# Kernel optimization log

Measured on AMD Instinct MI355X. Metric: run time of the kernel, lower is better.

## Reference

```python
"""Two layers of a hybrid diffusion / flow-matching backbone serving two request groups with the same weights.

Layer 0 (even): RMSNorm + adaLN, then one combined input projection whose columns feed
  mixer A (bidirectional HGRN2 gated linear recurrence, 8 heads, 128x128 state per head and direction) and
  mixer B (chunked gMLP spatial gating, 4 head groups, 128x128 position mixing per group);
  the outputs are concatenated into one output projection; gated residual add.
Layer 1 (odd): RMSNorm + adaLN, then mixer C (FNet-style real 2-D DFT over (positions, channels)
  in 4 channel groups) followed by a linear map; gated residual add.
Every layer: RMSNorm + adaLN, gated ConvFFN (depthwise width-3 centred conv between up-projection
  and SiLU gating); gated residual add. One final RMSNorm.

Group (i), context pass: x_prompt (BATCH, SEQ, D_MODEL) modulated by c_ctx (D_MODEL,); context
  tokens read only context tokens; HGRN2 scans start from zero state.
Group (ii), denoising step: x_sample (DEC_BATCH, DEC_SEQ, D_MODEL) on a grid of width GRID_W,
  modulated by c (DEC_BATCH, D_MODEL); each HGRN2 direction starts from the cached final context
  state of that direction, state_l0_hgrn (DEC_BATCH, 2, A_HEADS, A_DK, A_DV) (axis 1 = forward/backward).

Returns (y_prompt, y_sample, state_l0_hgrn_new):
  y_prompt          (BATCH, SEQ, D_MODEL)
  y_sample          (DEC_BATCH, DEC_SEQ, D_MODEL)
  state_l0_hgrn_new (BATCH, 2, A_HEADS, A_DK, A_DV)  final context scan states of layer 0, [fwd, bwd]
"""
import jax, jax.numpy as jnp
from jax import lax

D_MODEL = 2048
BATCH = 16
SEQ = 256
DEPTH = 2
DEC_BATCH = 8
DEC_SEQ = 1024

GRID_W = 64
A_WIDTH = 1024
A_HEADS = 8
A_DK = A_WIDTH // A_HEADS
A_DV = A_WIDTH // A_HEADS
B_WIDTH = 1024
B_GROUPS = 4
B_CHUNK = 128
C_GROUPS = 4
SCAN_CHUNK = 64
D_FF = 5632
CONV_W = 3
N_HGRN_LAYERS = (DEPTH + 1) // 2
IN_WIDTH_0 = 5 * A_WIDTH + 2 * B_WIDTH
IN_SPLITS = (A_WIDTH, 2 * A_WIDTH, 3 * A_WIDTH, 4 * A_WIDTH, 5 * A_WIDTH, 5 * A_WIDTH + B_WIDTH)
EPS = 1e-6


def _rmsnorm(x, g):
    xf = x.astype(jnp.float32)
    y = xf * lax.rsqrt(jnp.mean(xf * xf, axis=-1, keepdims=True) + EPS)
    return (y * g.astype(jnp.float32)).astype(x.dtype)


def _gla_scan(q, k, v, logf, s0):
    bsz, n, h, _ = q.shape
    dv = v.shape[-1]
    nc = n // SCAN_CHUNK

    def blocks(t):
        return t.reshape(bsz, nc, SCAN_CHUNK, h, t.shape[-1]).transpose(1, 0, 3, 2, 4)

    q, k, v, logf = blocks(q), blocks(k), blocks(v), blocks(logf)
    b = jnp.cumsum(logf, axis=3)
    mid = SCAN_CHUNK // 2
    ref = b[:, :, :, mid - 1:mid, :]
    b_last = b[:, :, :, -1:, :]
    scores = jnp.einsum('nbhik,nbhjk->nbhij', q * jnp.exp(b - ref), k * jnp.exp(ref - b))
    lower = jnp.tril(jnp.ones((SCAN_CHUNK, SCAN_CHUNK), dtype=bool))
    scores = jnp.where(lower, scores, 0.0)
    o_intra = jnp.einsum('nbhij,nbhjv->nbhiv', scores, v)
    q_in = q * jnp.exp(b)
    k_out = k * jnp.exp(b_last - b)
    decay = jnp.exp(b_last[:, :, :, 0, :])

    def step(S, xs):
        qc, kc, vc, dc = xs
        o = jnp.einsum('bhik,bhkv->bhiv', qc, S)
        S = dc[..., None] * S + jnp.einsum('bhjk,bhjv->bhkv', kc, vc)
        return S, o

    s_final, o_inter = lax.scan(step, s0, (q_in, k_out, v, decay))
    o = (o_intra + o_inter).transpose(1, 0, 3, 2, 4).reshape(bsz, n, h, dv)
    return o, s_final


def _mixers_ab(h, w_in, lb_f, lb_b, gnorm, vnorm, ws, bs, w_out, s0):
    bsz, n, _ = h.shape
    f32 = jnp.float32
    proj = h @ w_in
    qa, fzf, fzb, ia, ga, ub, vb = jnp.split(proj, IN_SPLITS, axis=-1)

    def heads(t):
        return t.astype(f32).reshape(bsz, n, A_HEADS, -1)

    q = heads(jax.nn.silu(qa)) * (A_DK ** -0.5)
    v = heads(ia)

    def gates(fz, lb):
        lbh = lb.reshape(A_HEADS, A_DK)
        f = lbh + (1.0 - lbh) * jax.nn.sigmoid(heads(fz))
        return 1.0 - f, jnp.log(f)

    k_f, lf_f = gates(fzf, lb_f)
    k_b, lf_b = gates(fzb, lb_b)
    s0 = s0.astype(f32)
    o_fwd, s_fwd = _gla_scan(q, k_f, v, lf_f, s0[:, 0])
    o_rev, s_bwd = _gla_scan(jnp.flip(q, 1), jnp.flip(k_b, 1), jnp.flip(v, 1), jnp.flip(lf_b, 1), s0[:, 1])
    o_rec = _rmsnorm(o_fwd + jnp.flip(o_rev, 1), gnorm)
    out_a = (o_rec.reshape(bsz, n, A_WIDTH) * jax.nn.silu(ga.astype(f32))).astype(h.dtype)

    u = jax.nn.gelu(ub)
    vv = jax.nn.gelu(vb)
    nck = n // B_CHUNK
    cg = B_WIDTH // B_GROUPS
    vv = _rmsnorm(vv.reshape(bsz, nck, B_CHUNK, B_GROUPS, cg), vnorm.reshape(B_GROUPS, cg))
    mixed = jnp.einsum('gpq,bnqgc->bnpgc', ws, vv) + bs.T[:, :, None]
    out_b = u * mixed.reshape(bsz, n, B_WIDTH)

    out = jnp.concatenate([out_a, out_b], axis=-1) @ w_out
    return out, jnp.stack([s_fwd, s_bwd], axis=1)


def _fourier_mix(h):
    bsz, n, d = h.shape
    hf = h.astype(jnp.float32).reshape(bsz, n, C_GROUPS, d // C_GROUPS)
    return jnp.fft.fftn(hf, axes=(1, 3), norm='ortho').real.reshape(bsz, n, d).astype(h.dtype)


def _conv_ffn(h, w_up, cw, cb, w_down, n_rows):
    bsz, n, _ = h.shape
    up = (h @ w_up).reshape(bsz, n_rows, n // n_rows, 2 * D_FF)
    pad = jnp.pad(up, ((0, 0), (0, 0), (1, 1), (0, 0)))
    conv = pad[:, :, :-2] * cw[0] + pad[:, :, 1:-1] * cw[1] + pad[:, :, 2:] * cw[2] + cb
    gate, val = jnp.split(conv.reshape(bsz, n, 2 * D_FF), 2, axis=-1)
    return (jax.nn.silu(gate) * val) @ w_down


def setup_inputs(seed: int = 0) -> dict:
    key = jax.random.key(seed)
    ks = iter(jax.random.split(key, 48))

    def nrm(shape, scale):
        return scale * jax.random.normal(next(ks), shape, jnp.float32)

    def gain(shape):
        return 1.0 + 0.01 * jax.random.normal(next(ks), shape, jnp.float32)

    d = D_MODEL
    inp = {}
    inp['x_prompt'] = nrm((BATCH, SEQ, d), 1.0)
    inp['x_sample'] = nrm((DEC_BATCH, DEC_SEQ, d), 1.0)
    inp['state_l0_hgrn'] = nrm((DEC_BATCH, 2, A_HEADS, A_DK, A_DV), 0.5)
    inp['c'] = nrm((DEC_BATCH, d), 1.0)
    inp['c_ctx'] = nrm((d,), 1.0)
    inp['mod_w_0'] = nrm((d, 6 * d), 0.5 * d ** -0.5)
    inp['mod_b_0'] = nrm((6 * d,), 0.01)
    inp['norm1_0'] = gain((d,))
    inp['w_in_0'] = nrm((d, IN_WIDTH_0), d ** -0.5)
    inp['hgrn_lb'] = nrm((2, N_HGRN_LAYERS + 1, A_WIDTH), 1.0)
    inp['hgrn_gnorm_0'] = gain((A_DV,))
    inp['gmlp_vnorm_0'] = gain((B_WIDTH,))
    inp['gmlp_ws_0'] = nrm((B_GROUPS, B_CHUNK, B_CHUNK), B_CHUNK ** -0.5)
    inp['gmlp_bs_0'] = nrm((B_GROUPS, B_CHUNK), 0.1)
    inp['w_out_0'] = nrm((A_WIDTH + B_WIDTH, d), (A_WIDTH + B_WIDTH) ** -0.5)
    inp['norm2_0'] = gain((d,))
    inp['ffn_up_0'] = nrm((d, 2 * D_FF), d ** -0.5)
    inp['ffn_conv_w_0'] = nrm((CONV_W, 2 * D_FF), CONV_W ** -0.5)
    inp['ffn_conv_b_0'] = nrm((2 * D_FF,), 0.01)
    inp['ffn_down_0'] = nrm((D_FF, d), D_FF ** -0.5)
    inp['mod_w_1'] = nrm((d, 6 * d), 0.5 * d ** -0.5)
    inp['mod_b_1'] = nrm((6 * d,), 0.01)
    inp['norm1_1'] = gain((d,))
    inp['w_out_1'] = nrm((d, d), d ** -0.5)
    inp['norm2_1'] = gain((d,))
    inp['ffn_up_1'] = nrm((d, 2 * D_FF), d ** -0.5)
    inp['ffn_conv_w_1'] = nrm((CONV_W, 2 * D_FF), CONV_W ** -0.5)
    inp['ffn_conv_b_1'] = nrm((2 * D_FF,), 0.01)
    inp['ffn_down_1'] = nrm((D_FF, d), D_FF ** -0.5)
    inp['final_norm'] = gain((d,))
    return inp


def reference(x_prompt, x_sample, state_l0_hgrn, c, c_ctx,
              mod_w_0, mod_b_0, norm1_0, w_in_0, hgrn_lb, hgrn_gnorm_0, gmlp_vnorm_0, gmlp_ws_0, gmlp_bs_0,
              w_out_0, norm2_0, ffn_up_0, ffn_conv_w_0, ffn_conv_b_0, ffn_down_0,
              mod_w_1, mod_b_1, norm1_1, w_out_1, norm2_1, ffn_up_1, ffn_conv_w_1, ffn_conv_b_1, ffn_down_1,
              final_norm):
    layers = [
        {'mod_w': mod_w_0, 'mod_b': mod_b_0, 'norm1': norm1_0, 'norm2': norm2_0, 'up': ffn_up_0,
         'cw': ffn_conv_w_0, 'cb': ffn_conv_b_0, 'down': ffn_down_0, 'w_in': w_in_0, 'gnorm': hgrn_gnorm_0,
         'vnorm': gmlp_vnorm_0, 'ws': gmlp_ws_0, 'bs': gmlp_bs_0, 'w_out': w_out_0},
        {'mod_w': mod_w_1, 'mod_b': mod_b_1, 'norm1': norm1_1, 'norm2': norm2_1, 'up': ffn_up_1,
         'cw': ffn_conv_w_1, 'cb': ffn_conv_b_1, 'down': ffn_down_1, 'w_out': w_out_1},
    ]
    lb_all = jnp.cumsum(jax.nn.softmax(hgrn_lb.astype(jnp.float32), axis=1), axis=1)

    def run_trunk(x, cond, s0_list, n_rows):
        states = []
        for l in range(DEPTH):
            p = layers[l]
            mod = (jax.nn.silu(cond) @ p['mod_w'] + p['mod_b'])[:, None, :]
            sh1, sc1, g1, sh2, sc2, g2 = jnp.split(mod, 6, axis=-1)
            h = _rmsnorm(x, p['norm1']) * (1.0 + sc1) + sh1
            if l % 2 == 0:
                j = l // 2
                mix, s = _mixers_ab(h, p['w_in'], lb_all[0, j], lb_all[1, j], p['gnorm'], p['vnorm'],
                                    p['ws'], p['bs'], p['w_out'], s0_list[j])
                states.append(s)
            else:
                mix = _fourier_mix(h) @ p['w_out']
            x = x + g1 * mix
            h = _rmsnorm(x, p['norm2']) * (1.0 + sc2) + sh2
            x = x + g2 * _conv_ffn(h, p['up'], p['cw'], p['cb'], p['down'], n_rows)
        return _rmsnorm(x, final_norm), states

    zero_state = jnp.zeros((x_prompt.shape[0], 2, A_HEADS, A_DK, A_DV), jnp.float32)
    y_prompt, ctx_states = run_trunk(x_prompt, c_ctx[None, :], [zero_state] * N_HGRN_LAYERS, 1)
    state_l0_hgrn_new = ctx_states[0].astype(x_prompt.dtype)

    n_rows = x_sample.shape[1] // GRID_W
    y_sample, _ = run_trunk(x_sample, c, [state_l0_hgrn], n_rows)
    return (y_prompt, y_sample, state_l0_hgrn_new)
```

## Files before the change

kernel.hip:

```cpp
#include <hip/hip_runtime.h>
#include <hip/hip_cooperative_groups.h>
#include <cstdio>
#include <cstdint>
namespace cg = cooperative_groups;

#ifndef MK_FUSED
#define MK_FUSED 1
#endif

#define LAS __attribute__((address_space(3)))
typedef unsigned short bf16_t;
typedef short bf16x8 __attribute__((ext_vector_type(8)));
typedef float f32x4 __attribute__((ext_vector_type(4)));
typedef float f32x2 __attribute__((ext_vector_type(2)));
typedef unsigned u32x4 __attribute__((ext_vector_type(4)));
typedef unsigned u32x2 __attribute__((ext_vector_type(2)));

constexpr int D = 2048, T = 12288, TCTX = 4096;
constexpr int DFF = 5632, DFF2 = 11264, INW = 7168, AW = 1024;
constexpr int NPH = 17;
constexpr int NT = 512;

constexpr size_t WS_CTL = 0;
constexpr size_t WS_MOD = 65536;
constexpr size_t WS_WIN = WS_MOD + (size_t)2 * 9 * 12288 * 4;
constexpr size_t WS_WOUT0 = WS_WIN + (size_t)INW * D * 2;
constexpr size_t WS_WUP0 = WS_WOUT0 + (size_t)D * D * 2;
constexpr size_t WS_WDN0 = WS_WUP0 + (size_t)DFF2 * D * 2;
constexpr size_t WS_WOUT1 = WS_WDN0 + (size_t)D * DFF * 2;
constexpr size_t WS_WUP1 = WS_WOUT1 + (size_t)D * D * 2;
constexpr size_t WS_WDN1 = WS_WUP1 + (size_t)DFF2 * D * 2;
constexpr size_t WS_DFTC = WS_WDN1 + (size_t)D * DFF * 2;
constexpr size_t WS_DFT256 = WS_DFTC + (size_t)1024 * 512 * 2;
constexpr size_t WS_DFT1024 = WS_DFT256 + (size_t)256 * 512 * 2;
constexpr size_t WS_H = WS_DFT1024 + (size_t)1024 * 2048 * 2;
constexpr size_t WS_CAT = WS_H + (size_t)T * D * 2;
constexpr size_t WS_R1 = WS_CAT + (size_t)T * D * 2;
constexpr size_t WS_Q = WS_R1;
constexpr size_t WS_V = WS_Q + (size_t)T * AW * 2;
constexpr size_t WS_GA = WS_V + (size_t)T * AW * 2;
constexpr size_t WS_U = WS_GA + (size_t)T * AW * 2;
constexpr size_t WS_VV = WS_U + (size_t)T * AW * 2;
constexpr size_t WS_LF = WS_VV + (size_t)T * AW * 2;
constexpr size_t WS_OF = WS_LF + (size_t)T * 2048 * 4;
constexpr size_t WS_OB = WS_OF + (size_t)T * AW * 4;
constexpr size_t WS_R1_END = WS_OB + (size_t)T * AW * 4;
constexpr size_t WS_ACT = WS_R1;
constexpr size_t WS_PQT = WS_R1;
constexpr size_t WS_END = WS_R1_END;
static_assert(WS_ACT + (size_t)T * DFF * 2 <= WS_R1_END && WS_PQT + (size_t)2048 * 2 * T * 2 <= WS_R1_END, "aliases fit");

constexpr int LDS_BYTES = 147456;
constexpr int LDS_XCH = 131072;
constexpr int LDS_MISC = 131072 + 8192;

__device__ __forceinline__ unsigned f2bf(float f) { unsigned u = __builtin_bit_cast(unsigned, f); return (u + 0x7fffu + ((u >> 16) & 1u)) >> 16; }
__device__ __forceinline__ unsigned pk2(float lo, float hi) { unsigned r; asm("v_cvt_pk_bf16_f32 %0, %1, %2" : "=v"(r) : "v"(lo), "v"(hi)); return r; }
__device__ __forceinline__ float bflo(unsigned w) { return __builtin_bit_cast(float, w << 16); }
__device__ __forceinline__ float bfhi(unsigned w) { return __builtin_bit_cast(float, w & 0xffff0000u); }
__device__ __forceinline__ float bf2f(bf16_t b) { return __builtin_bit_cast(float, (unsigned)b << 16); }
__device__ __forceinline__ float wave_sum(float v) {
#pragma unroll
    for (int o = 1; o < 64; o <<= 1) v += __shfl_xor(v, o);
    return v;
}
__device__ __forceinline__ float fast_sigmoid(float x) { return __builtin_amdgcn_rcpf(1.0f + __expf(-x)); }
__device__ __forceinline__ float silu_f(float x) { return x * fast_sigmoid(x); }
__device__ __forceinline__ float gelu_tanh_f(float x) { const float u = 1.5957691216057308f * (x + 0.044715f * x * x * x); return x * fast_sigmoid(u); }
__device__ __forceinline__ int row_bi(int pm) { return pm < 16 ? 0 : 1 + ((pm - 16) >> 2); }
#define LDS_WAIT() asm volatile("s_waitcnt lgkmcnt(0)" ::: "memory")

namespace pg8 {
constexpr int BM = 256, BK = 64, HALF = 128, HTB = HALF * BK * 2, NXCD = 8, WGM = 8;
__device__ __forceinline__ int lds_byte(int r, int c) { const int st = (r >> 4) * 2 + (c >> 5), rr = r & 15, cc = c & 31, ob = rr * 64 + cc * 2; return st * 1024 + (ob ^ (((ob >> 9) & 1) << 5)); }
__device__ __forceinline__ void stage_rc(int b, int& R, int& C) { const int st = b / 1024, sb = b % 1024, swz = sb ^ (((sb >> 9) & 1) << 5); R = (st >> 1) * 16 + swz / 64; C = (st & 1) * 32 + (swz % 64) / 2; }
__device__ __forceinline__ int perm32(int rho) { const int n = rho >> 4, i = rho & 15; return 8 * (i >> 2) + 4 * n + (i & 3); }
__device__ __forceinline__ int permA_conv(int R) { return 8 * (16 * (R >> 6) + (R & 15)) + ((R >> 4) & 3); }

struct Unit { const char* A; const char* B; int e0, e1, e2, e3; };

__device__ __forceinline__ void tile_order(int L, int nM, int nN, int& pm, int& pn) {
    const int nwg = nM * nN; int wgid = L;
    { const int q = nwg / NXCD, r = nwg % NXCD, xcd = wgid % NXCD, off = wgid / NXCD; wgid = (xcd < r ? xcd * (q + 1) : r * (q + 1) + (xcd - r) * q) + off; }
    const int nig = WGM * nN, gid = wgid / nig, fm = gid * WGM, gsz = (nM - fm) < WGM ? (nM - fm) : WGM;
    pm = fm + ((wgid % nig) % gsz); pn = (wgid % nig) / gsz;
}

template <class Epi, class Sched, bool SP2, int PERMA>
__device__ __forceinline__ void gemm_phase(LAS unsigned char* lds, const int lda, const int ldb, const int nt, const size_t hstepA, const size_t hstepB, const Sched& S, const Epi& E) {
    const int tid = threadIdx.x, wid = __builtin_amdgcn_readfirstlane(tid >> 6), lane = tid & 63, wr = wid >> 2, wc = wid & 3, fr = lane & 15, fq = lane >> 4;
    unsigned voffA[2], voffB[2];
#pragma unroll
    for (int i = 0; i < 2; ++i) { int R, C; stage_rc(tid * 16 + i * 8192, R, C); const int Ra = PERMA ? permA_conv(R) : R; const int Rb = (R & ~31) + perm32(R & 31);
        voffA[i] = (unsigned)(Ra * lda + C) * 2u; voffB[i] = (unsigned)(Rb * ldb + C) * 2u; }
    const size_t kstep = (size_t)(BK * 2);
    const unsigned ldsw = (unsigned)wid * 1024u;
    const int aoff = lds_byte(wr * 64 + fr, fq * 8), boff = lds_byte(wc * 32 + fr, fq * 8);
#define PG8_SA(b, h) (((b) * 2 + (h)) * HTB)
#define PG8_SB(b, h) ((4 + (b) * 2 + (h)) * HTB)
#define PG8_STAGE(bufoff, gbase, voff) do { _Pragma("unroll") for (int _i = 0; _i < 2; ++_i) \
        __builtin_amdgcn_global_load_lds((const unsigned*)((const char*)(gbase) + (voff)[_i]), (LAS unsigned*)(lds + (bufoff) + ldsw + _i * 8192), 16, 0, 0); } while (0)
#define PG8_LDA(dst, b, h) do { _Pragma("unroll") for (int m = 0; m < 4; ++m) _Pragma("unroll") for (int k = 0; k < 2; ++k) dst[m][k] = *(const LAS bf16x8*)(lds + PG8_SA(b, h) + aoff + m * 2048 + k * 1024); } while (0)
#define PG8_LDB(dst, b, h) do { _Pragma("unroll") for (int n = 0; n < 2; ++n) _Pragma("unroll") for (int k = 0; k < 2; ++k) dst[n][k] = *(const LAS bf16x8*)(lds + PG8_SB(b, h) + boff + n * 2048 + k * 1024); } while (0)
#define PG8_MMA(ai, bj, At, Bt) do { __builtin_amdgcn_s_setprio(1); _Pragma("unroll") for (int m = 0; m < 4; ++m) _Pragma("unroll") for (int n = 0; n < 2; ++n) _Pragma("unroll") for (int k = 0; k < 2; ++k) \
        acc[ai][bj][m][n] = __builtin_amdgcn_mfma_f32_16x16x32_bf16(Bt[n][k], At[m][k], acc[ai][bj][m][n], 0, 0, 0); __builtin_amdgcn_s_setprio(0); } while (0)
#define PG8_WAIT_V(n) asm volatile("s_waitcnt vmcnt(" #n ")" ::: "memory")
#define PG8_WAIT_L(n) asm volatile("s_waitcnt lgkmcnt(" #n ")" ::: "memory")
#define PG8_BAR __builtin_amdgcn_s_barrier()
#define PG8_SCHED __builtin_amdgcn_sched_barrier(0)
    Unit cur, nxt; int ui = 0;
    if (!S.next(0, cur)) return;
    f32x4 acc[2][2][4][2];
#pragma unroll
    for (int a = 0; a < 2; ++a)
#pragma unroll
        for (int b = 0; b < 2; ++b)
#pragma unroll
            for (int m = 0; m < 4; ++m)
#pragma unroll
                for (int n = 0; n < 2; ++n) acc[a][b][m][n] = (f32x4){0.f, 0.f, 0.f, 0.f};
    bf16x8 At[4][2], B0[2][2], B1[2][2];
    const char* cA = cur.A; const char* cB = cur.B;
    if constexpr (SP2) {
        PG8_STAGE(PG8_SB(0, 0), cB, voffB); PG8_STAGE(PG8_SB(0, 1), cB + hstepB, voffB); PG8_STAGE(PG8_SA(0, 0), cA, voffA); PG8_STAGE(PG8_SA(0, 1), cA + hstepA, voffA);
        if (wr == 1) PG8_BAR;
        PG8_WAIT_V(2); PG8_BAR;
        PG8_STAGE(PG8_SB(1, 0), cB + kstep, voffB); PG8_STAGE(PG8_SA(1, 0), cA + kstep, voffA); PG8_STAGE(PG8_SB(1, 1), cB + hstepB + kstep, voffB);
        PG8_WAIT_V(6); PG8_BAR;
    } else {
        PG8_STAGE(PG8_SB(0, 0), cB, voffB); PG8_STAGE(PG8_SA(0, 0), cA, voffA); PG8_STAGE(PG8_SB(0, 1), cB + hstepB, voffB); PG8_STAGE(PG8_SA(0, 1), cA + hstepA, voffA);
        if (wr == 1) PG8_BAR;
        PG8_WAIT_V(4); PG8_BAR;
        PG8_STAGE(PG8_SB(1, 0), cB + kstep, voffB); PG8_STAGE(PG8_SA(1, 0), cA + kstep, voffA); PG8_STAGE(PG8_SB(1, 1), cB + hstepB + kstep, voffB);
        PG8_WAIT_V(6); PG8_BAR;
    }
    for (;;) {
        const bool has_next = S.next(ui + 1, nxt);
        const char* nA = has_next ? nxt.A : cA; const char* nB = has_next ? nxt.B : cB;
        for (int t = 0; t < nt; t += 2) {
            const bool last = (t == nt - 2);
            const char* a1 = cA + (size_t)(t + 1) * kstep;
            const char* a2 = last ? nA : cA + (size_t)(t + 2) * kstep; const char* b2 = last ? nB : cB + (size_t)(t + 2) * kstep;
            const char* a3 = a2 + kstep; const char* b3 = b2 + kstep;
            if constexpr (SP2) {
            PG8_LDB(B0, 0, 0); PG8_LDB(B1, 0, 1); PG8_SCHED; PG8_LDA(At, 0, 0); PG8_STAGE(PG8_SA(1, 1), a1 + hstepA, voffA);
            PG8_WAIT_V(8); PG8_WAIT_L(0); PG8_BAR; PG8_MMA(0, 0, At, B0); PG8_MMA(0, 1, At, B1); PG8_BAR; PG8_SCHED;
            PG8_LDA(At, 0, 1); PG8_STAGE(PG8_SB(0, 0), b2, voffB); PG8_STAGE(PG8_SB(0, 1), b2 + hstepB, voffB); PG8_STAGE(PG8_SA(0, 0), a2, voffA);
            PG8_WAIT_V(8); PG8_WAIT_L(0); PG8_BAR; PG8_MMA(1, 0, At, B0); PG8_MMA(1, 1, At, B1); PG8_BAR; PG8_SCHED;
            PG8_LDB(B0, 1, 0); PG8_LDB(B1, 1, 1); PG8_SCHED; PG8_LDA(At, 1, 0); PG8_STAGE(PG8_SA(0, 1), a2 + hstepA, voffA);
            PG8_WAIT_V(8); PG8_WAIT_L(0); PG8_BAR; PG8_MMA(0, 0, At, B0); PG8_MMA(0, 1, At, B1); PG8_BAR; PG8_SCHED;
            PG8_LDA(At, 1, 1); PG8_STAGE(PG8_SB(1, 0), b3, voffB); PG8_STAGE(PG8_SB(1, 1), b3 + hstepB, voffB); PG8_STAGE(PG8_SA(1, 0), a3, voffA);
            PG8_WAIT_V(8); PG8_WAIT_L(0); PG8_BAR; PG8_MMA(1, 0, At, B0); PG8_MMA(1, 1, At, B1); PG8_BAR; PG8_SCHED;
            } else {
            PG8_LDB(B0, 0, 0); PG8_SCHED; PG8_LDA(At, 0, 0); PG8_STAGE(PG8_SA(1, 1), a1 + hstepA, voffA);
            PG8_WAIT_L(8); PG8_BAR; PG8_WAIT_L(0); PG8_MMA(0, 0, At, B0); PG8_BAR; PG8_SCHED;
            PG8_LDB(B1, 0, 1); PG8_STAGE(PG8_SB(0, 0), b2, voffB);
            PG8_BAR; PG8_WAIT_L(0); PG8_MMA(0, 1, At, B1); PG8_BAR;
            PG8_LDA(At, 0, 1); PG8_STAGE(PG8_SA(0, 0), a2, voffA);
            PG8_BAR; PG8_WAIT_L(0); PG8_MMA(1, 0, At, B0); PG8_BAR; PG8_SCHED;
            PG8_STAGE(PG8_SB(0, 1), b2 + hstepB, voffB);
            PG8_WAIT_V(6); PG8_BAR; PG8_MMA(1, 1, At, B1); PG8_BAR;
            PG8_LDB(B0, 1, 0); PG8_SCHED; PG8_LDA(At, 1, 0); PG8_STAGE(PG8_SA(0, 1), a2 + hstepA, voffA);
            PG8_WAIT_L(8); PG8_BAR; PG8_WAIT_L(0); PG8_MMA(0, 0, At, B0); PG8_BAR; PG8_SCHED;
            PG8_LDB(B1, 1, 1); PG8_STAGE(PG8_SB(1, 0), b3, voffB);
            PG8_BAR; PG8_WAIT_L(0); PG8_MMA(0, 1, At, B1); PG8_BAR;
            PG8_LDA(At, 1, 1); PG8_STAGE(PG8_SA(1, 0), a3, voffA);
            PG8_BAR; PG8_WAIT_L(0); PG8_MMA(1, 0, At, B0); PG8_BAR; PG8_SCHED;
            PG8_STAGE(PG8_SB(1, 1), b3 + hstepB, voffB);
            PG8_WAIT_V(6); PG8_BAR; PG8_MMA(1, 1, At, B1); PG8_BAR;
            }
        }
        if (wr == 0) PG8_BAR;
        E(acc, cur, wr, wc, fr, fq);
        if (!has_next) break;
#pragma unroll
        for (int a = 0; a < 2; ++a)
#pragma unroll
            for (int b = 0; b < 2; ++b)
#pragma unroll
                for (int m = 0; m < 4; ++m)
#pragma unroll
                    for (int n = 0; n < 2; ++n) acc[a][b][m][n] = (f32x4){0.f, 0.f, 0.f, 0.f};
        cur = nxt; cA = nA; cB = nB; ++ui;
        if (wr == 1) PG8_BAR;
    }
    PG8_WAIT_V(0);
    PG8_BAR;
#undef PG8_SA
#undef PG8_SB
#undef PG8_STAGE
#undef PG8_LDA
#undef PG8_LDB
#undef PG8_MMA
#undef PG8_WAIT_V
#undef PG8_WAIT_L
#undef PG8_BAR
#undef PG8_SCHED
}
}
using pg8::Unit;
typedef f32x4 Acc[2][2][4][2];

struct SchedDense {
    int nM, nN, G, c; const char* A; const char* B; size_t astep, bstep; int reps;
    __device__ __forceinline__ bool next(int i, Unit& u) const {
        long L = (long)i * G + c; if (L >= (long)reps * nM * nN) return false; L %= (long)nM * nN;
        int pm, pn; pg8::tile_order((int)L, nM, nN, pm, pn);
        u.A = A + (size_t)pm * astep; u.B = B + (size_t)pn * bstep; u.e0 = pm; u.e1 = pn; u.e2 = 0; u.e3 = 0; return true;
    }
};
struct SchedF1 {
    int G, c; const char* A; const char* B;
    __device__ __forceinline__ bool next(int i, Unit& u) const {
        const long L = (long)i * G + c; if (L >= 16 * 48) return false;
        int pmm, pn; pg8::tile_order((int)L, 16, 48, pmm, pn);
        const int g = pmm >> 2, pmd = pmm & 3;
        u.A = A + (size_t)pmd * 256 * 512 * 2; u.B = B + ((size_t)pn * 256 * D + (size_t)g * 512) * 2; u.e0 = pmd; u.e1 = pn; u.e2 = g; u.e3 = 0; return true;
    }
};
struct SchedF2 {
    int G, c, smp; const char* A; const char* B;
    __device__ __forceinline__ bool next(int i, Unit& u) const {
        const long L = (long)i * G + c;
        if (smp) { if (L >= 256) return false; const int l = (int)L, pn2 = l & 1, pm = (l >> 1) & 3, g = (l >> 3) & 3, s = l >> 5;
            u.A = A + (size_t)pm * 256 * 2048 * 2; u.B = B + (((size_t)(g * 512 + pn2 * 256)) * (2 * T) + 2 * (size_t)(TCTX + 1024 * s)) * 2;
            u.e0 = (TCTX + 1024 * s + 256 * pm) >> 8; u.e1 = g * 2 + pn2; u.e2 = 0; u.e3 = 0; return true; }
        if (L >= 128) return false; const int l = (int)L, pn2 = l & 1, g = (l >> 1) & 3, s = l >> 3;
        u.A = A; u.B = B + (((size_t)(g * 512 + pn2 * 256)) * (2 * T) + 2 * (size_t)(256 * s)) * 2;
        u.e0 = s; u.e1 = g * 2 + pn2; u.e2 = 0; u.e3 = 0; return true;
    }
};

struct EpiInProj {
    bf16_t *Q, *V, *GA, *U, *VV; float* LF; const float* lbraw;
    __device__ __forceinline__ void operator()(Acc& acc, const Unit& u, int wr, int wc, int fr, int fq) const {
        const int pm = u.e0, pn = u.e1, seg = pn >> 2;
        const int row0 = pm * 256 + wr * 64 + fr, cs0 = (pn & 3) * 256 + wc * 32 + 8 * fq;
#pragma unroll
        for (int bj = 0; bj < 2; ++bj) {
            const int col = cs0 + bj * 128;
            if (seg == 1 || seg == 2) {
                const float* l0 = lbraw + (seg - 1) * 2048 + col;
                float lb[8];
#pragma unroll
                for (int j = 0; j < 8; ++j) lb[j] = fast_sigmoid(l0[j] - l0[1024 + j]);
#pragma unroll
                for (int ai = 0; ai < 2; ++ai)
#pragma unroll
                    for (int m = 0; m < 4; ++m) {
                        const int row = row0 + ai * 128 + m * 16;
                        f32x4 o0, o1;
#pragma unroll
                        for (int e = 0; e < 4; ++e) { o0[e] = __logf(lb[e] + (1.f - lb[e]) * fast_sigmoid(acc[ai][bj][m][0][e])); o1[e] = __logf(lb[4 + e] + (1.f - lb[4 + e]) * fast_sigmoid(acc[ai][bj][m][1][e])); }
                        float* p = LF + (size_t)row * 2048 + (seg - 1) * 1024 + col;
                        *(f32x4*)p = o0; *(f32x4*)(p + 4) = o1;
                    }
            } else {
                bf16_t* base = seg == 0 ? Q : seg == 3 ? V : seg == 4 ? GA : seg == 5 ? U : VV;
#pragma unroll
                for (int ai = 0; ai < 2; ++ai)
#pragma unroll
                    for (int m = 0; m < 4; ++m) {
                        const int row = row0 + ai * 128 + m * 16;
                        f32x4 v0 = acc[ai][bj][m][0], v1 = acc[ai][bj][m][1];
                        if (seg == 0) {
#pragma unroll
                            for (int e = 0; e < 4; ++e) { v0[e] = silu_f(v0[e]) * 0.08838834764831845f; v1[e] = silu_f(v1[e]) * 0.08838834764831845f; }
                        } else if (seg == 4) {
#pragma unroll
                            for (int e = 0; e < 4; ++e) { v0[e] = silu_f(v0[e]); v1[e] = silu_f(v1[e]); }
                        } else if (seg >= 5) {
#pragma unroll
                            for (int e = 0; e < 4; ++e) { v0[e] = gelu_tanh_f(v0[e]); v1[e] = gelu_tanh_f(v1[e]); }
                        }
                        u32x4 w; w.x = pk2(v0[0], v0[1]); w.y = pk2(v0[2], v0[3]); w.z = pk2(v1[0], v1[1]); w.w = pk2(v1[2], v1[3]);
                        *(u32x4*)(base + (size_t)row * 1024 + col) = w;
                    }
            }
        }
    }
};
struct EpiResid {
    const float* xin0; const float* xin1; float* xout; const float* gate;
    __device__ __forceinline__ void operator()(Acc& acc, const Unit& u, int wr, int wc, int fr, int fq) const {
        const int pm = u.e0, pn = u.e1;
        const int row0 = pm * 256 + wr * 64 + fr, col0 = pn * 256 + wc * 32 + 8 * fq;
        const float* g = gate + (size_t)row_bi(pm) * 12288 + col0;
        const float* xin = pm < 16 ? xin0 : xin1 - (size_t)TCTX * D;
#pragma unroll
        for (int bj = 0; bj < 2; ++bj) {
            const f32x4 g0 = *(const f32x4*)(g + bj * 128), g1 = *(const f32x4*)(g + bj * 128 + 4);
#pragma unroll
            for (int ai = 0; ai < 2; ++ai)
#pragma unroll
                for (int m = 0; m < 4; ++m) {
                    const size_t off = (size_t)(row0 + ai * 128 + m * 16) * D + col0 + bj * 128;
                    const f32x4 x0 = *(const f32x4*)(xin + off), x1 = *(const f32x4*)(xin + off + 4);
                    *(f32x4*)(xout + off) = x0 + g0 * acc[ai][bj][m][0]; *(f32x4*)(xout + off + 4) = x1 + g1 * acc[ai][bj][m][1];
                }
        }
    }
};
__device__ __forceinline__ float dpp_shr1(float src, float old) { return __builtin_bit_cast(float, __builtin_amdgcn_update_dpp(__builtin_bit_cast(int, old), __builtin_bit_cast(int, src), 0x111, 0xf, 0xf, false)); }
__device__ __forceinline__ float dpp_shl1(float src, float old) { return __builtin_bit_cast(float, __builtin_amdgcn_update_dpp(__builtin_bit_cast(int, old), __builtin_bit_cast(int, src), 0x101, 0xf, 0xf, false)); }
struct EpiConv {
    bf16_t* ACT; const float* cw; const float* cb; LAS float* xch;
    __device__ __forceinline__ void operator()(Acc& acc, const Unit& u, int wr, int wc, int fr, int fq) const {
        const int pm = u.e0, pn = u.e1; const bool ctx = pm < 16;
        LAS float* mine = xch + (wr * 4 + wc) * 64; const LAS float* other = xch + ((wr ^ 1) * 4 + wc) * 64;
        if (wr == 0) { if (fr == 15) {
#pragma unroll
            for (int bj = 0; bj < 2; ++bj)
#pragma unroll
                for (int n = 0; n < 2; ++n) *(LAS f32x4*)(mine + ((bj * 2 + n) * 4 + fq) * 4) = acc[1][bj][3][n]; } }
        else { if (fr == 0) {
#pragma unroll
            for (int bj = 0; bj < 2; ++bj)
#pragma unroll
                for (int n = 0; n < 2; ++n) *(LAS f32x4*)(mine + ((bj * 2 + n) * 4 + fq) * 4) = acc[0][bj][0][n]; } }
        LDS_WAIT(); __builtin_amdgcn_s_barrier(); asm volatile("" ::: "memory");
        const bool zl = !ctx && fr == 8, zr = !ctx && fr == 7;
        const int wcol0 = 128 * pn + 32 * wc + 8 * fq;
#pragma unroll
        for (int bj = 0; bj < 2; ++bj)
#pragma unroll
            for (int n = 0; n < 2; ++n) {
                const float* wp = cw + bj * DFF + wcol0 + 4 * n;
                const f32x4 w0 = *(const f32x4*)wp, w1 = *(const f32x4*)(wp + DFF2), w2 = *(const f32x4*)(wp + 2 * DFF2), bb = *(const f32x4*)(cb + bj * DFF + wcol0 + 4 * n);
                f32x4 hv = *(const LAS f32x4*)(other + ((bj * 2 + n) * 4 + fq) * 4); if (!ctx) hv = (f32x4){0.f, 0.f, 0.f, 0.f};
#pragma unroll
                for (int e = 0; e < 4; ++e) {
                    float x[8];
#pragma unroll
                    for (int j = 0; j < 8; ++j) x[j] = acc[j >> 2][bj][j & 3][n][e];
                    float left = dpp_shr1(x[7], wr == 1 ? hv[e] : 0.f);
                    float right = dpp_shl1(x[0], wr == 0 ? hv[e] : 0.f);
                    if (zl) left = 0.f; if (zr) right = 0.f;
#pragma unroll
                    for (int j = 0; j < 8; ++j) {
                        const float xm = j == 0 ? left : x[j - 1], xp = j == 7 ? right : x[j + 1];
                        acc[j >> 2][bj][j & 3][n][e] = w0[e] * xm + w1[e] * x[j] + w2[e] * xp + bb[e];
                    }
                }
            }
#pragma unroll
        for (int ai = 0; ai < 2; ++ai)
#pragma unroll
            for (int m = 0; m < 4; ++m) {
                const int tok = pm * 256 + 8 * (16 * wr + fr) + 4 * ai + m;
                f32x4 o0, o1;
#pragma unroll
                for (int e = 0; e < 4; ++e) { o0[e] = silu_f(acc[ai][0][m][0][e]) * acc[ai][1][m][0][e]; o1[e] = silu_f(acc[ai][0][m][1][e]) * acc[ai][1][m][1][e]; }
                u32x4 w; w.x = pk2(o0[0], o0[1]); w.y = pk2(o0[2], o0[3]); w.z = pk2(o1[0], o1[1]); w.w = pk2(o1[2], o1[3]);
                *(u32x4*)(ACT + (size_t)tok * DFF + wcol0) = w;
            }
    }
};
struct EpiF1 {
    bf16_t* PQT;
    __device__ __forceinline__ void operator()(Acc& acc, const Unit& u, int wr, int wc, int fr, int fq) const {
        const int pmd = u.e0, pn = u.e1, g = u.e2, which = pmd >> 1;
        int sb2, N, n0;
        if (pn < 16) { sb2 = 2 * 256 * pn; N = 256; n0 = 0; } else { const int s = (pn - 16) >> 2; sb2 = 2 * (TCTX + 1024 * s); N = 1024; n0 = ((pn - 16) & 3) * 256; }
        const int c0 = g * 512 + (pmd & 1) * 256 + wr * 64 + fr;
        bf16_t* base = PQT + (size_t)sb2 + which * N + n0 + wc * 32 + 8 * fq;
#pragma unroll
        for (int ai = 0; ai < 2; ++ai)
#pragma unroll
            for (int m = 0; m < 4; ++m) {
                bf16_t* rowp = base + (size_t)(c0 + ai * 128 + m * 16) * (2 * T);
#pragma unroll
                for (int bj = 0; bj < 2; ++bj) { const f32x4 v0 = acc[ai][bj][m][0], v1 = acc[ai][bj][m][1];
                    u32x4 w; w.x = pk2(v0[0], v0[1]); w.y = pk2(v0[2], v0[3]); w.z = pk2(v1[0], v1[1]); w.w = pk2(v1[2], v1[3]);
                    *(u32x4*)(rowp + bj * 128) = w; }
            }
    }
};
struct EpiBf16 {
    bf16_t* O; int ldo;
    __device__ __forceinline__ void operator()(Acc& acc, const Unit& u, int wr, int wc, int fr, int fq) const {
        const int row0 = u.e0 * 256 + wr * 64 + fr, col0 = u.e1 * 256 + wc * 32 + 8 * fq;
#pragma unroll
        for (int ai = 0; ai < 2; ++ai)
#pragma unroll
            for (int m = 0; m < 4; ++m) {
                bf16_t* rowp = O + (size_t)(row0 + ai * 128 + m * 16) * ldo + col0;
#pragma unroll
                for (int bj = 0; bj < 2; ++bj) { const f32x4 v0 = acc[ai][bj][m][0], v1 = acc[ai][bj][m][1];
                    u32x4 w; w.x = pk2(v0[0], v0[1]); w.y = pk2(v0[2], v0[3]); w.z = pk2(v1[0], v1[1]); w.w = pk2(v1[2], v1[3]);
                    *(u32x4*)(rowp + bj * 128) = w; }
            }
    }
};

struct Args { const float* in[30]; float* out; unsigned char* ws; int ph_lo, ph_hi; };

__device__ __forceinline__ void p0_transpose_item(const float* W, int K, int N, bf16_t* WT, LAS float* scr, int item, int lane, int up) {
    const int nblk = N / 32, kb = item / nblk, nb = item % nblk, k0 = 64 * kb, n0 = 32 * nb;
#pragma unroll 8
    for (int i = 0; i < 32; ++i) { const int kk = 2 * i + (lane >> 5); scr[kk * 33 + (lane & 31)] = W[(size_t)(k0 + kk) * N + n0 + (lane & 31)]; }
    LDS_WAIT(); asm volatile("" ::: "memory");
    const int c = lane & 7;
#pragma unroll
    for (int j = 0; j < 4; ++j) { const int n = (lane >> 3) + 8 * j; const LAS float* s = scr + (8 * c) * 33 + n;
        u32x4 o; o.x = pk2(s[0 * 33], s[1 * 33]); o.y = pk2(s[2 * 33], s[3 * 33]); o.z = pk2(s[4 * 33], s[5 * 33]); o.w = pk2(s[6 * 33], s[7 * 33]);
        int nn = n0 + n;
        if (up) { const int bjj = nn >= DFF ? 1 : 0, cgc = nn - bjj * DFF; nn = (cgc >> 7) * 256 + bjj * 128 + (cgc & 127); }
        *(u32x4*)(WT + (size_t)nn * K + k0 + 8 * c) = o; }
    LDS_WAIT(); asm volatile("" ::: "memory");
}
__device__ __forceinline__ void phase_prologue(const Args& a, LAS unsigned char* lds, int vcu, int G) {
    const int tid = threadIdx.x, lane = tid & 63, wave = __builtin_amdgcn_readfirstlane(tid >> 6);
    unsigned char* ws = a.ws;
    __syncthreads();
    if (vcu < 192) {
        const int l = vcu / 96, n0 = (vcu % 96) * 128;
        const float* Wm = a.in[l ? 20 : 5]; const float* bm = a.in[l ? 21 : 6];
        LAS float* S = (LAS float*)lds;
        for (int i = tid; i < 2048 * 9; i += NT) { const int k = i / 9, bi = i % 9; const float cv = bi == 0 ? a.in[4][k] : a.in[3][(bi - 1) * 2048 + k]; S[k * 12 + bi] = silu_f(cv); }
        __syncthreads();
        const int l4 = tid & 31, rg = tid >> 5;
        f32x4 accm[9];
#pragma unroll
        for (int bi = 0; bi < 9; ++bi) accm[bi] = (f32x4){0.f, 0.f, 0.f, 0.f};
#pragma unroll 4
        for (int kk = 0; kk < 128; ++kk) {
            const int k = rg + 16 * kk;
            const f32x4 w = *(const f32x4*)(Wm + (size_t)k * 12288 + n0 + 4 * l4);
            const f32x4 s0 = *(const LAS f32x4*)(S + k * 12), s1 = *(const LAS f32x4*)(S + k * 12 + 4); const float s8 = S[k * 12 + 8];
            accm[0] += s0[0] * w; accm[1] += s0[1] * w; accm[2] += s0[2] * w; accm[3] += s0[3] * w;
            accm[4] += s1[0] * w; accm[5] += s1[1] * w; accm[6] += s1[2] * w; accm[7] += s1[3] * w; accm[8] += s8 * w;
        }
        __syncthreads();
        LAS float* red = (LAS float*)lds;
#pragma unroll
        for (int bi = 0; bi < 9; ++bi) *(LAS f32x4*)(red + (rg * 9 + bi) * 128 + 4 * l4) = accm[bi];
        __syncthreads();
        float* MOD = (float*)(ws + WS_MOD) + (size_t)l * 9 * 12288;
        for (int o = tid; o < 9 * 128; o += NT) { const int bi = o >> 7, n = o & 127; float s = bm[n0 + n];
#pragma unroll
            for (int r = 0; r < 16; ++r) s += red[(r * 9 + bi) * 128 + n];
            MOD[(size_t)bi * 12288 + n0 + n] = s; }
        __syncthreads();
    }
    {
        const int gt = vcu * NT + tid, GT = G * NT;
        bf16_t* DC = (bf16_t*)(ws + WS_DFTC); bf16_t* D256 = (bf16_t*)(ws + WS_DFT256); bf16_t* D1024 = (bf16_t*)(ws + WS_DFT1024);
        for (int i = gt; i < 1024 * 512; i += GT) { const int r = i >> 9, k = i & 511, c = r & 511; const float ang = 2.0f * (float)((c * k) & 511) * (1.0f / 512.0f);
            const float v = (r < 512 ? cospif(ang) : sinpif(ang)) * 0.04419417382415922f; DC[i] = (bf16_t)f2bf(v); }
        for (int i = gt; i < 256 * 512; i += GT) { const int p = i >> 9, k = i & 511, n = k & 255; const float ang = 2.0f * (float)((p * n) & 255) * (1.0f / 256.0f);
            const float v = (k < 256 ? cospif(ang) : -sinpif(ang)) * 0.0625f; D256[i] = (bf16_t)f2bf(v); }
        for (int i = gt; i < 1024 * 2048; i += GT) { const int p = i >> 11, k = i & 2047, n = k & 1023; const float ang = 2.0f * (float)((p * n) & 1023) * (1.0f / 1024.0f);
            const float v = (k < 1024 ? cospif(ang) : -sinpif(ang)) * 0.03125f; D1024[i] = (bf16_t)f2bf(v); }
    }
    {
        LAS float* scr = (LAS float*)(lds + wave * 8448);
        const int gw = vcu * 8 + wave, NGW = G * 8;
        constexpr int I_IN = 32 * (INW / 32), I_O = 32 * (D / 32), I_UP = 32 * (DFF2 / 32), I_DN = (DFF / 64) * (D / 32);
        constexpr int NITEMS = I_IN + 2 * I_O + 2 * I_UP + 2 * I_DN;
        for (int it = gw; it < NITEMS; it += NGW) {
            int r = it;
            if (r < I_IN) { p0_transpose_item(a.in[8], D, INW, (bf16_t*)(ws + WS_WIN), scr, r, lane, 0); continue; } r -= I_IN;
            if (r < I_O) { p0_transpose_item(a.in[14], D, D, (bf16_t*)(ws + WS_WOUT0), scr, r, lane, 0); continue; } r -= I_O;
            if (r < I_O) { p0_transpose_item(a.in[23], D, D, (bf16_t*)(ws + WS_WOUT1), scr, r, lane, 0); continue; } r -= I_O;
            if (r < I_UP) { p0_transpose_item(a.in[16], D, DFF2, (bf16_t*)(ws + WS_WUP0), scr, r, lane, 1); continue; } r -= I_UP;
            if (r < I_UP) { p0_transpose_item(a.in[25], D, DFF2, (bf16_t*)(ws + WS_WUP1), scr, r, lane, 1); continue; } r -= I_UP;
            if (r < I_DN) { p0_transpose_item(a.in[19], DFF, D, (bf16_t*)(ws + WS_WDN0), scr, r, lane, 0); continue; } r -= I_DN;
            p0_transpose_item(a.in[28], DFF, D, (bf16_t*)(ws + WS_WDN1), scr, r, lane, 0);
        }
    }
}

__device__ __forceinline__ void phase_norm_mod(const float* x0, const float* x1, const float* nw, const float* sh, const float* sc, bf16_t* H, int vcu, int G) {
    const int lane = threadIdx.x & 63, wave = __builtin_amdgcn_readfirstlane(threadIdx.x >> 6);
    const int gw = vcu * 8 + wave, NGW = G * 8;
    for (int row = gw; row < T; row += NGW) {
        const float* xr = row < TCTX ? x0 + (size_t)row * D : x1 + (size_t)(row - TCTX) * D;
        const int bi = row < TCTX ? 0 : 1 + ((row - TCTX) >> 10);
        f32x4 v[8]; float s = 0.f;
#pragma unroll
        for (int j = 0; j < 8; ++j) { v[j] = *(const f32x4*)(xr + 4 * lane + 256 * j); s += (v[j][0] * v[j][0] + v[j][1] * v[j][1]) + (v[j][2] * v[j][2] + v[j][3] * v[j][3]); }
        const float rstd = rsqrtf(wave_sum(s) * (1.0f / D) + 1e-6f);
        const float* shp = sh + (size_t)bi * 12288; const float* scp = sc + (size_t)bi * 12288;
#pragma unroll
        for (int j = 0; j < 8; ++j) { const int c = 4 * lane + 256 * j;
            const f32x4 w = *(const f32x4*)(nw + c), a1 = *(const f32x4*)(scp + c), a0 = *(const f32x4*)(shp + c);
            f32x4 o;
#pragma unroll
            for (int e = 0; e < 4; ++e) o[e] = v[j][e] * rstd * w[e] * (1.0f + a1[e]) + a0[e];
            u32x2 p; p.x = pk2(o[0], o[1]); p.y = pk2(o[2], o[3]);
            *(u32x2*)(H + (size_t)row * D + c) = p; }
    }
}
__device__ __forceinline__ void phase_final_norm(float* X, const float* nw, int vcu, int G) {
    const int lane = threadIdx.x & 63, wave = __builtin_amdgcn_readfirstlane(threadIdx.x >> 6);
    const int gw = vcu * 8 + wave, NGW = G * 8;
    for (int row = gw; row < T; row += NGW) {
        float* xr = X + (size_t)row * D;
        f32x4 v[8]; float s = 0.f;
#pragma unroll
        for (int j = 0; j < 8; ++j) { v[j] = *(const f32x4*)(xr + 4 * lane + 256 * j); s += (v[j][0] * v[j][0] + v[j][1] * v[j][1]) + (v[j][2] * v[j][2] + v[j][3] * v[j][3]); }
        const float rstd = rsqrtf(wave_sum(s) * (1.0f / D) + 1e-6f);
#pragma unroll
        for (int j = 0; j < 8; ++j) { const int c = 4 * lane + 256 * j; const f32x4 w = *(const f32x4*)(nw + c); *(f32x4*)(xr + c) = v[j] * rstd * w; }
    }
}

constexpr int P128 = 136, P64 = 72;
constexpr int SC_QS = 0, SC_KS = SC_QS + 64 * P128 * 2, SC_QI = SC_KS + 64 * P128 * 2, SC_KO = SC_QI + 64 * P128 * 2, SC_VT = SC_KO + 128 * P64 * 2,
              SC_SC = SC_VT + 128 * P64 * 2, SC_ST = SC_SC + 64 * P64 * 2, SC_TOT = SC_ST + 128 * P128 * 2, SC_DEC = SC_TOT + 4 * 128 * 4, SC_END = SC_DEC + 128 * 4;
static_assert(SC_END <= LDS_BYTES, "scan LDS");
__device__ __forceinline__ void scan_item(const Args& a, LAS unsigned char* lds, int seqbase, int N, int b_state, int h, int dir, bool ctx, int b_out) {
    const int tid = threadIdx.x, lane = tid & 63, w = __builtin_amdgcn_readfirstlane(tid >> 6), fr = lane & 15, fq = lane >> 4;
    unsigned char* ws = a.ws;
    const bf16_t* Qg = (const bf16_t*)(ws + WS_Q) + h * 128; const bf16_t* Vg = (const bf16_t*)(ws + WS_V) + h * 128;
    const float* LFg = (const float*)(ws + WS_LF) + dir * 1024 + h * 128;
    float* Og = (float*)(ws + (dir ? WS_OB : WS_OF)) + h * 128;
    LAS bf16_t* QS = (LAS bf16_t*)(lds + SC_QS); LAS bf16_t* KS = (LAS bf16_t*)(lds + SC_KS); LAS bf16_t* QI = (LAS bf16_t*)(lds + SC_QI);
    LAS bf16_t* KO = (LAS bf16_t*)(lds + SC_KO); LAS bf16_t* VT = (LAS bf16_t*)(lds + SC_VT); LAS bf16_t* SCm = (LAS bf16_t*)(lds + SC_SC);
    LAS bf16_t* ST = (LAS bf16_t*)(lds + SC_ST); LAS float* TOT = (LAS float*)(lds + SC_TOT); LAS float* DEC = (LAS float*)(lds + SC_DEC);
    const int ch = tid & 127, seg = tid >> 7;
    f32x4 accS[8];
    if (ctx) {
#pragma unroll
        for (int kt = 0; kt < 8; ++kt) accS[kt] = (f32x4){0.f, 0.f, 0.f, 0.f};
    } else {
        const float* s0 = a.in[2] + ((size_t)(b_state * 2 + dir) * 8 + h) * 16384;
#pragma unroll
        for (int kt = 0; kt < 8; ++kt)
#pragma unroll
            for (int e = 0; e < 4; ++e) accS[kt][e] = s0[(16 * kt + 4 * fq + e) * 128 + 16 * w + fr];
    }
    __syncthreads();
#pragma unroll
    for (int kt = 0; kt < 8; ++kt) { u32x2 p; p.x = pk2(accS[kt][0], accS[kt][1]); p.y = pk2(accS[kt][2], accS[kt][3]); *(LAS u32x2*)(ST + (16 * w + fr) * P128 + 16 * kt + 4 * fq) = p; }
    const int nc = N >> 6;
    for (int c = 0; c < nc; ++c) {
        float lf[16], qv[16]; unsigned short vv16[16];
#pragma unroll
        for (int ii = 0; ii < 16; ++ii) {
            const int i = 64 * c + 16 * seg + ii; const int tok = seqbase + (dir ? N - 1 - i : i);
            lf[ii] = LFg[(size_t)tok * 2048 + ch]; qv[ii] = bf2f(Qg[(size_t)tok * 1024 + ch]); vv16[ii] = Vg[(size_t)tok * 1024 + ch];
        }
        float bcs[16]; float run = 0.f;
#pragma unroll
        for (int ii = 0; ii < 16; ++ii) { run += lf[ii]; bcs[ii] = run; }
        TOT[seg * 128 + ch] = run;
        __syncthreads();
        const float t0 = TOT[ch], t1 = TOT[128 + ch], t2 = TOT[256 + ch], t3 = TOT[384 + ch];
        const float offs = seg == 0 ? 0.f : seg == 1 ? t0 : seg == 2 ? t0 + t1 : t0 + t1 + t2;
        const float ref = t0 + t1, blast = (t0 + t1) + (t2 + t3);
        if (seg == 0) DEC[ch] = __expf(blast);
        unsigned kow[8], vtw[8];
#pragma unroll
        for (int ii = 0; ii < 16; ii += 2) {
            float ko2[2];
#pragma unroll
            for (int d = 0; d < 2; ++d) {
                const int i2 = ii + d, i = 16 * seg + i2; const float b = bcs[i2] + offs; const float kf = 1.0f - __expf(lf[i2]);
                QS[i * P128 + ch] = (bf16_t)f2bf(qv[i2] * __expf(b - ref));
                KS[i * P128 + ch] = (bf16_t)f2bf(kf * __expf(ref - b));
                QI[i * P128 + ch] = (bf16_t)f2bf(qv[i2] * __expf(b));
                ko2[d] = kf * __expf(blast - b);
            }
            kow[ii >> 1] = pk2(ko2[0], ko2[1]); vtw[ii >> 1] = (unsigned)vv16[ii] | ((unsigned)vv16[ii + 1] << 16);
        }
        *(LAS u32x4*)(KO + ch * P64 + 16 * seg) = (u32x4){kow[0], kow[1], kow[2], kow[3]}; *(LAS u32x4*)(KO + ch * P64 + 16 * seg + 8) = (u32x4){kow[4], kow[5], kow[6], kow[7]};
        *(LAS u32x4*)(VT + ch * P64 + 16 * seg) = (u32x4){vtw[0], vtw[1], vtw[2], vtw[3]}; *(LAS u32x4*)(VT + ch * P64 + 16 * seg + 8) = (u32x4){vtw[4], vtw[5], vtw[6], vtw[7]};
        __syncthreads();
        {
            const int it = w >> 1;
#pragma unroll
            for (int jj = 0; jj < 2; ++jj) {
                const int jt = 2 * (w & 1) + jj;
                f32x4 d = (f32x4){0.f, 0.f, 0.f, 0.f};
                if (jt <= it) {
#pragma unroll
                    for (int ks = 0; ks < 4; ++ks) {
                        const bf16x8 af = *(const LAS bf16x8*)(KS + (16 * jt + fr) * P128 + 32 * ks + 8 * fq);
                        const bf16x8 bf = *(const LAS bf16x8*)(QS + (16 * it + fr) * P128 + 32 * ks + 8 * fq);
                        d = __builtin_amdgcn_mfma_f32_16x16x32_bf16(af, bf, d, 0, 0, 0);
                    }
                }
                const int i = 16 * it + fr, j0 = 16 * jt + 4 * fq;
#pragma unroll
                for (int e = 0; e < 4; ++e) if (j0 + e > i) d[e] = 0.f;
                u32x2 p; p.x = pk2(d[0], d[1]); p.y = pk2(d[2], d[3]);
                *(LAS u32x2*)(SCm + i * P64 + j0) = p;
            }
        }
        __syncthreads();
        f32x4 oacc[4];
#pragma unroll
        for (int it = 0; it < 4; ++it) oacc[it] = (f32x4){0.f, 0.f, 0.f, 0.f};
        {
            bf16x8 stf[4], vtf[2];
#pragma unroll
            for (int ks = 0; ks < 4; ++ks) stf[ks] = *(const LAS bf16x8*)(ST + (16 * w + fr) * P128 + 32 * ks + 8 * fq);
#pragma unroll
            for (int ks = 0; ks < 2; ++ks) vtf[ks] = *(const LAS bf16x8*)(VT + (16 * w + fr) * P64 + 32 * ks + 8 * fq);
#pragma unroll
            for (int it = 0; it < 4; ++it) {
#pragma unroll
                for (int ks = 0; ks < 4; ++ks) { const bf16x8 qf = *(const LAS bf16x8*)(QI + (16 * it + fr) * P128 + 32 * ks + 8 * fq); oacc[it] = __builtin_amdgcn_mfma_f32_16x16x32_bf16(stf[ks], qf, oacc[it], 0, 0, 0); }
#pragma unroll
                for (int ks = 0; ks < 2; ++ks) { const bf16x8 sf = *(const LAS bf16x8*)(SCm + (16 * it + fr) * P64 + 32 * ks + 8 * fq); oacc[it] = __builtin_amdgcn_mfma_f32_16x16x32_bf16(vtf[ks], sf, oacc[it], 0, 0, 0); }
            }
#pragma unroll
            for (int kt = 0; kt < 8; ++kt) {
                const f32x4 dc = *(const LAS f32x4*)(DEC + 16 * kt + 4 * fq);
                accS[kt] = accS[kt] * dc;
#pragma unroll
                for (int ks = 0; ks < 2; ++ks) { const bf16x8 kf = *(const LAS bf16x8*)(KO + (16 * kt + fr) * P64 + 32 * ks + 8 * fq); accS[kt] = __builtin_amdgcn_mfma_f32_16x16x32_bf16(kf, vtf[ks], accS[kt], 0, 0, 0); }
            }
        }
#pragma unroll
        for (int it = 0; it < 4; ++it) { const int i = 64 * c + 16 * it + fr; const int tok = seqbase + (dir ? N - 1 - i : i); *(f32x4*)(Og + (size_t)tok * 1024 + 16 * w + 4 * fq) = oacc[it]; }
#pragma unroll
        for (int kt = 0; kt < 8; ++kt) { u32x2 p; p.x = pk2(accS[kt][0], accS[kt][1]); p.y = pk2(accS[kt][2], accS[kt][3]); *(LAS u32x2*)(ST + (16 * w + fr) * P128 + 16 * kt + 4 * fq) = p; }
    }
    if (ctx) {
        float* so = a.out + (size_t)T * D + ((size_t)(b_out * 2 + dir) * 8 + h) * 16384;
#pragma unroll
        for (int kt = 0; kt < 8; ++kt)
#pragma unroll
            for (int e = 0; e < 4; ++e) so[(16 * kt + 4 * fq + e) * 128 + 16 * w + fr] = accS[kt][e];
    }
}

constexpr int MB_WS = 0, MB_BV = 128 * P128 * 2, MB_END = MB_BV + 256 * P128 * 2;
static_assert(MB_END <= LDS_BYTES, "mixer-B LDS");
__device__ __forceinline__ void mixb_item(const Args& a, LAS unsigned char* lds, int cbk, int g) {
    const int tid = threadIdx.x, lane = tid & 63, w = __builtin_amdgcn_readfirstlane(tid >> 6), fr = lane & 15, fq = lane >> 4;
    unsigned char* ws = a.ws;
    LAS bf16_t* WSl = (LAS bf16_t*)(lds + MB_WS); LAS bf16_t* BV = (LAS bf16_t*)(lds + MB_BV);
    const bf16_t* VVg = (const bf16_t*)(ws + WS_VV) + (size_t)cbk * 128 * 1024 + g * 256;
    const bf16_t* Ug = (const bf16_t*)(ws + WS_U) + (size_t)cbk * 128 * 1024 + g * 256;
    bf16_t* CAT = (bf16_t*)(ws + WS_CAT) + (size_t)cbk * 128 * D + 1024 + g * 256;
    const float* wsg = a.in[12] + (size_t)g * 16384; const float* vn = a.in[11] + g * 256; const float* bsg = a.in[13] + g * 128;
    __syncthreads();
#pragma unroll
    for (int j = 0; j < 8; ++j) { const int idx = (tid + j * NT) * 4, p = idx >> 7, q = idx & 127; const f32x4 v = *(const f32x4*)(wsg + idx);
        u32x2 o; o.x = pk2(v[0], v[1]); o.y = pk2(v[2], v[3]); *(LAS u32x2*)(WSl + p * P128 + q) = o; }
    {
        const int q = tid >> 2, qt = tid & 3;
        u32x4 raw[8]; float ss = 0.f;
#pragma unroll
        for (int j = 0; j < 8; ++j) { raw[j] = *(const u32x4*)(VVg + (size_t)q * 1024 + qt * 64 + 8 * j);
#pragma unroll
            for (int e = 0; e < 4; ++e) { const float lo = bflo(raw[j][e]), hi = bfhi(raw[j][e]); ss += lo * lo + hi * hi; } }
        ss += __shfl_xor(ss, 1); ss += __shfl_xor(ss, 2);
        const float rstd = rsqrtf(ss * (1.0f / 256.0f) + 1e-6f);
#pragma unroll
        for (int j = 0; j < 8; ++j)
#pragma unroll
            for (int e = 0; e < 4; ++e) { const int c = qt * 64 + 8 * j + 2 * e;
                BV[c * P128 + q] = (bf16_t)f2bf(bflo(raw[j][e]) * rstd * vn[c]); BV[(c + 1) * P128 + q] = (bf16_t)f2bf(bfhi(raw[j][e]) * rstd * vn[c + 1]); }
    }
    __syncthreads();
    const int wr2 = w >> 2, wc2 = w & 3;
    f32x4 acc[4][4];
#pragma unroll
    for (int mt = 0; mt < 4; ++mt)
#pragma unroll
        for (int nt = 0; nt < 4; ++nt) acc[mt][nt] = (f32x4){0.f, 0.f, 0.f, 0.f};
#pragma unroll
    for (int ks = 0; ks < 4; ++ks) {
        bf16x8 wf[4], vf[4];
#pragma unroll
        for (int mt = 0; mt < 4; ++mt) wf[mt] = *(const LAS bf16x8*)(WSl + (64 * wr2 + 16 * mt + fr) * P128 + 32 * ks + 8 * fq);
#pragma unroll
        for (int nt = 0; nt < 4; ++nt) vf[nt] = *(const LAS bf16x8*)(BV + (64 * wc2 + 16 * nt + fr) * P128 + 32 * ks + 8 * fq);
#pragma unroll
        for (int mt = 0; mt < 4; ++mt)
#pragma unroll
            for (int nt = 0; nt < 4; ++nt) acc[mt][nt] = __builtin_amdgcn_mfma_f32_16x16x32_bf16(vf[nt], wf[mt], acc[mt][nt], 0, 0, 0);
    }
#pragma unroll
    for (int mt = 0; mt < 4; ++mt) {
        const int p = 64 * wr2 + 16 * mt + fr; const float bsv = bsg[p];
#pragma unroll
        for (int nt = 0; nt < 4; ++nt) { const int c = 64 * wc2 + 16 * nt + 4 * fq;
            const u32x2 uu = *(const u32x2*)(Ug + (size_t)p * 1024 + c);
            u32x2 o; o.x = pk2(bflo(uu.x) * (acc[mt][nt][0] + bsv), bfhi(uu.x) * (acc[mt][nt][1] + bsv)); o.y = pk2(bflo(uu.y) * (acc[mt][nt][2] + bsv), bfhi(uu.y) * (acc[mt][nt][3] + bsv));
            *(u32x2*)(CAT + (size_t)p * D + c) = o; }
    }
}
__device__ __forceinline__ void mixer_work(const Args& a, LAS unsigned char* lds, int it) {
    if (it < 128) { const int s = it >> 4, h = (it >> 1) & 7, dir = it & 1; scan_item(a, lds, TCTX + 1024 * s, 1024, s, h, dir, false, 0); }
    else if (it < 384) { const int j = it - 128, s = j >> 4, h = (j >> 1) & 7, dir = j & 1; scan_item(a, lds, 256 * s, 256, 0, h, dir, true, s); }
    else { const int j = it - 384; mixb_item(a, lds, j >> 2, j & 3); }
}
__device__ __forceinline__ void phase_mixers(const Args& a, LAS unsigned char* lds, int vcu, int G) {
    if (G == 256) {
        const int j = vcu - 128, n = vcu < 128 ? 1 : 5;
        for (int q = 0; q < n; ++q) { const int it = vcu < 128 ? vcu : (q < 2 ? 128 + 2 * j + q : 384 + 3 * j + (q - 2)); mixer_work(a, lds, it); }
    } else { for (int it = vcu; it < 768; it += G) mixer_work(a, lds, it); }
}
__device__ __forceinline__ void phase_finalize_a(const Args& a, int vcu, int G) {
    const int lane = threadIdx.x & 63, wave = __builtin_amdgcn_readfirstlane(threadIdx.x >> 6);
    const int gw = vcu * 8 + wave, NGW = G * 8;
    unsigned char* ws = a.ws;
    const float* OF = (const float*)(ws + WS_OF); const float* OB = (const float*)(ws + WS_OB); const bf16_t* GA = (const bf16_t*)(ws + WS_GA); bf16_t* CAT = (bf16_t*)(ws + WS_CAT);
    const int col = (lane >> 3) * 128 + (lane & 7) * 16, vc = (lane & 7) * 16;
    f32x4 gn[4];
#pragma unroll
    for (int j = 0; j < 4; ++j) gn[j] = *(const f32x4*)(a.in[10] + vc + 4 * j);
    for (int row = gw; row < T; row += NGW) {
        f32x4 v[4]; float ss = 0.f;
#pragma unroll
        for (int j = 0; j < 4; ++j) { v[j] = *(const f32x4*)(OF + (size_t)row * 1024 + col + 4 * j) + *(const f32x4*)(OB + (size_t)row * 1024 + col + 4 * j); ss += (v[j][0] * v[j][0] + v[j][1] * v[j][1]) + (v[j][2] * v[j][2] + v[j][3] * v[j][3]); }
        ss += __shfl_xor(ss, 1); ss += __shfl_xor(ss, 2); ss += __shfl_xor(ss, 4);
        const float rstd = rsqrtf(ss * (1.0f / 128.0f) + 1e-6f);
        const u32x4 g0 = *(const u32x4*)(GA + (size_t)row * 1024 + col), g1 = *(const u32x4*)(GA + (size_t)row * 1024 + col + 8);
        u32x4 o0, o1;
#pragma unroll
        for (int e = 0; e < 4; ++e) {
            const int j = e >> 1, k = (e & 1) * 2;
            o0[e] = pk2(v[j][k] * rstd * gn[j][k] * bflo(g0[e]), v[j][k + 1] * rstd * gn[j][k + 1] * bfhi(g0[e]));
            o1[e] = pk2(v[2 + j][k] * rstd * gn[2 + j][k] * bflo(g1[e]), v[2 + j][k + 1] * rstd * gn[2 + j][k + 1] * bfhi(g1[e]));
        }
        *(u32x4*)(CAT + (size_t)row * D + col) = o0; *(u32x4*)(CAT + (size_t)row * D + col + 8) = o1;
    }
}


#define XB_TMO      128
#define XB_XCNT(j)  (256  + 64 * (j))
#define XB_XSUB(j)  (1280 + 64 * (j))
#define XB_XGEN(j)  (2304 + 64 * (j))
#define XB_TOP      3328
#define XB_TOPGEN   3392
#define XCD_BAR_WORDS 3456
#define XB_SPIN_CAP (1u << 18)
__device__ __forceinline__ unsigned xb_ld(unsigned* p)              { return __hip_atomic_load(p, __ATOMIC_RELAXED, __HIP_MEMORY_SCOPE_AGENT); }
__device__ __forceinline__ unsigned xb_add(unsigned* p, unsigned v) { return __hip_atomic_fetch_add(p, v, __ATOMIC_RELAXED, __HIP_MEMORY_SCOPE_AGENT); }
__device__ __forceinline__ unsigned xb_xcc_id() { return (unsigned)__builtin_amdgcn_s_getreg((3 << 11) | 20) & 0xFu; }
#define XB_SPIN(cond, bar) do { unsigned _sp = 0; while (cond) { __builtin_amdgcn_s_sleep(1); \
    if ((++_sp & 255u) == 0u) { if (xb_ld(&(bar)[XB_TMO])) break; if (_sp > XB_SPIN_CAP) { atomicAdd(&(bar)[XB_TMO], 1u); break; } } } } while (0)
struct XcdBarrier { unsigned* bar; unsigned x; volatile LAS unsigned* st; };
__device__ __forceinline__ XcdBarrier xcd_barrier_post(unsigned* bar, volatile LAS unsigned* st) {
    XcdBarrier b; b.bar = bar; b.x = xb_xcc_id(); b.st = st;
    if (threadIdx.x == 0) (void)xb_add(&bar[XB_XCNT(b.x)], 1u);
    return b;
}
__device__ __forceinline__ void xcd_barrier_complete(unsigned* bar, unsigned x, unsigned& nloc, unsigned& nx) {
    const unsigned G = gridDim.x * gridDim.y * gridDim.z;
    unsigned sum, cnt, mine, sp = 0u;
    for (;;) {
        sum = 0u; cnt = 0u; mine = 0u;
#pragma unroll
        for (unsigned j = 0; j < 16; ++j) { const unsigned c = xb_ld(&bar[XB_XCNT(j)]); sum += c; cnt += (c > 0u) ? 1u : 0u; mine = (j == x) ? c : mine; }
        if (sum == G) break;
        __builtin_amdgcn_s_sleep(1);
        if ((++sp & 255u) == 0u) { if (xb_ld(&bar[XB_TMO])) break; if (sp > XB_SPIN_CAP) { atomicAdd(&bar[XB_TMO], 1u); break; } }
    }
    nloc = mine > 0u ? mine : 1u; nx = cnt > 0u ? cnt : 1u;
}
__device__ __forceinline__ void xcd_barrier(const XcdBarrier& b) {
    asm volatile("s_waitcnt vmcnt(0)" ::: "memory");
    __syncthreads();
    if (threadIdx.x == 0) {
        unsigned* bar = b.bar;
        __builtin_amdgcn_s_waitcnt(0);
        unsigned nloc = b.st[0], nx = b.st[1];
        if (nloc == 0u) { xcd_barrier_complete(bar, b.x, nloc, nx); b.st[0] = nloc; b.st[1] = nx; }
        const unsigned old = xb_add(&bar[XB_XSUB(b.x)], 1u);
        const unsigned gen = old / nloc;
        if (old + 1u == (gen + 1u) * nloc) {
            __builtin_amdgcn_fence(__ATOMIC_RELEASE, "agent");
            asm volatile("s_waitcnt vmcnt(0)" ::: "memory");
            const unsigned og = xb_add(&bar[XB_TOP], 1u);
            const unsigned tg = og / nx;
            if (og + 1u == (tg + 1u) * nx) xb_add(&bar[XB_TOPGEN], 1u);
            else XB_SPIN(xb_ld(&bar[XB_TOPGEN]) == tg, bar);
            __builtin_amdgcn_fence(__ATOMIC_ACQUIRE, "agent");
            xb_add(&bar[XB_XGEN(b.x)], 1u);
            asm volatile("s_waitcnt vmcnt(0)" ::: "memory");
        } else {
            XB_SPIN(xb_ld(&bar[XB_XGEN(b.x)]) == gen, bar);
            __builtin_amdgcn_fence(__ATOMIC_ACQUIRE, "agent");
            asm volatile("s_waitcnt vmcnt(0)" ::: "memory");
        }
    }
    __syncthreads();
}

#ifndef PG8_SP2
#define PG8_SP2 true
#endif
__global__ void __launch_bounds__(NT, 2) mk_fwd(Args a) {
    extern __shared__ __attribute__((aligned(16))) unsigned char lds_raw[];
    LAS unsigned char* lds = (LAS unsigned char*)lds_raw;
    cg::grid_group grid = cg::this_grid();
    const int G = gridDim.x, bx = blockIdx.x;
    const int vcu = (G % 8 == 0) ? (bx % 8) * (G / 8) + bx / 8 : bx;
    unsigned char* ws = a.ws;
    const int lo = a.ph_lo, hi = a.ph_hi;
    if (threadIdx.x < 16) ((LAS unsigned*)(lds + LDS_MISC))[threadIdx.x] = 0u;
    __syncthreads();
    (void)xcd_barrier_post((unsigned*)(ws + WS_CTL), (volatile LAS unsigned*)(lds + LDS_MISC));
    if (lo == -12345) grid.sync();
    float* X = a.out;
    const float* MOD0 = (const float*)(ws + WS_MOD); const float* MOD1 = MOD0 + 9 * 12288;
    bf16_t* Hb = (bf16_t*)(ws + WS_H); bf16_t* CAT = (bf16_t*)(ws + WS_CAT); bf16_t* ACT = (bf16_t*)(ws + WS_ACT); bf16_t* PQT = (bf16_t*)(ws + WS_PQT);
#ifndef PHMASK
#define PHMASK 0x1FFFF
#endif
#define IN(k) (((PHMASK >> (k)) & 1) && lo <= (k) && (k) < hi)
#ifndef REPMASK
#define REPMASK 0
#endif
#ifndef REPN
#define REPN 2
#endif
#define REPS(k) for (int rep_ = 0; rep_ < (((REPMASK >> (k)) & 1) ? REPN : 1); ++rep_)
#define SEAM(k) do { if (IN(k) && IN((k) + 1)) { XcdBarrier b_; b_.bar = (unsigned*)(a.ws + WS_CTL); b_.x = xb_xcc_id(); b_.st = (volatile LAS unsigned*)(lds + LDS_MISC); xcd_barrier(b_); } } while (0)

    if (IN(0)) REPS(0) phase_prologue(a, lds, vcu, G);
    SEAM(0);
    if (IN(1)) REPS(1) phase_norm_mod(a.in[0], a.in[1], a.in[7], MOD0, MOD0 + D, Hb, vcu, G);
    SEAM(1);
    if (IN(2)) {
        SchedDense S{48, INW / 256, G, bx, (const char*)Hb, (const char*)(ws + WS_WIN), (size_t)256 * D * 2, (size_t)256 * D * 2, ((REPMASK >> 2) & 1) ? REPN : 1};
        EpiInProj E{(bf16_t*)(ws + WS_Q), (bf16_t*)(ws + WS_V), (bf16_t*)(ws + WS_GA), (bf16_t*)(ws + WS_U), (bf16_t*)(ws + WS_VV), (float*)(ws + WS_LF), a.in[9]};
        pg8::gemm_phase<EpiInProj, SchedDense, PG8_SP2, 0>(lds, D, D, D / 64, (size_t)128 * D * 2, (size_t)128 * D * 2, S, E);
    }
    SEAM(2);
    if (IN(3)) REPS(3) phase_mixers(a, lds, vcu, G);
    SEAM(3);
    if (IN(4)) REPS(4) phase_finalize_a(a, vcu, G);
    SEAM(4);
    if (IN(5)) {
        SchedDense S{48, 8, G, bx, (const char*)CAT, (const char*)(ws + WS_WOUT0), (size_t)256 * D * 2, (size_t)256 * D * 2, ((REPMASK >> 5) & 1) ? REPN : 1};
        EpiResid E{a.in[0], a.in[1], X, MOD0 + 2 * D};
        pg8::gemm_phase<EpiResid, SchedDense, PG8_SP2, 0>(lds, D, D, D / 64, (size_t)128 * D * 2, (size_t)128 * D * 2, S, E);
    }
    SEAM(5);
    if (IN(6)) REPS(6) phase_norm_mod(X, X + (size_t)TCTX * D, a.in[15], MOD0 + 3 * D, MOD0 + 4 * D, Hb, vcu, G);
    SEAM(6);
    if (IN(7)) {
        SchedDense S{48, DFF / 128, G, bx, (const char*)Hb, (const char*)(ws + WS_WUP0), (size_t)256 * D * 2, (size_t)256 * D * 2, ((REPMASK >> 7) & 1) ? REPN : 1};
        EpiConv E{ACT, a.in[17], a.in[18], (LAS float*)(lds + LDS_XCH)};
        pg8::gemm_phase<EpiConv, SchedDense, PG8_SP2, 1>(lds, D, D, D / 64, (size_t)4 * D * 2, (size_t)128 * D * 2, S, E);
    }
    SEAM(7);
    if (IN(8)) {
        SchedDense S{48, 8, G, bx, (const char*)ACT, (const char*)(ws + WS_WDN0), (size_t)256 * DFF * 2, (size_t)256 * DFF * 2, ((REPMASK >> 8) & 1) ? REPN : 1};
        EpiResid E{X, X + (size_t)TCTX * D, X, MOD0 + 5 * D};
        pg8::gemm_phase<EpiResid, SchedDense, PG8_SP2, 0>(lds, DFF, DFF, DFF / 64, (size_t)128 * DFF * 2, (size_t)128 * DFF * 2, S, E);
    }
    SEAM(8);
    if (IN(9)) REPS(9) phase_norm_mod(X, X + (size_t)TCTX * D, a.in[22], MOD1, MOD1 + D, Hb, vcu, G);
    SEAM(9);
    if (IN(10)) REPS(10) {
        SchedF1 S{G, bx, (const char*)(ws + WS_DFTC), (const char*)Hb};
        EpiF1 E{PQT};
        pg8::gemm_phase<EpiF1, SchedF1, PG8_SP2, 0>(lds, 512, D, 8, (size_t)128 * 512 * 2, (size_t)128 * D * 2, S, E);
    }
    SEAM(10);
    if (IN(11)) REPS(11) {
        { SchedF2 S{G, bx, 1, (const char*)(ws + WS_DFT1024), (const char*)PQT}; EpiBf16 E{CAT, D};
          pg8::gemm_phase<EpiBf16, SchedF2, PG8_SP2, 0>(lds, 2048, 2 * T, 32, (size_t)128 * 2048 * 2, (size_t)128 * 2 * T * 2, S, E); }
        { SchedF2 S{G, bx, 0, (const char*)(ws + WS_DFT256), (const char*)PQT}; EpiBf16 E{CAT, D};
          pg8::gemm_phase<EpiBf16, SchedF2, PG8_SP2, 0>(lds, 512, 2 * T, 8, (size_t)128 * 512 * 2, (size_t)128 * 2 * T * 2, S, E); }
    }
    SEAM(11);
    if (IN(12)) {
        SchedDense S{48, 8, G, bx, (const char*)CAT, (const char*)(ws + WS_WOUT1), (size_t)256 * D * 2, (size_t)256 * D * 2, ((REPMASK >> 12) & 1) ? REPN : 1};
        EpiResid E{X, X + (size_t)TCTX * D, X, MOD1 + 2 * D};
        pg8::gemm_phase<EpiResid, SchedDense, PG8_SP2, 0>(lds, D, D, D / 64, (size_t)128 * D * 2, (size_t)128 * D * 2, S, E);
    }
    SEAM(12);
    if (IN(13)) REPS(13) phase_norm_mod(X, X + (size_t)TCTX * D, a.in[24], MOD1 + 3 * D, MOD1 + 4 * D, Hb, vcu, G);
    SEAM(13);
    if (IN(14)) {
        SchedDense S{48, DFF / 128, G, bx, (const char*)Hb, (const char*)(ws + WS_WUP1), (size_t)256 * D * 2, (size_t)256 * D * 2, ((REPMASK >> 14) & 1) ? REPN : 1};
        EpiConv E{ACT, a.in[26], a.in[27], (LAS float*)(lds + LDS_XCH)};
        pg8::gemm_phase<EpiConv, SchedDense, PG8_SP2, 1>(lds, D, D, D / 64, (size_t)4 * D * 2, (size_t)128 * D * 2, S, E);
    }
    SEAM(14);
    if (IN(15)) {
        SchedDense S{48, 8, G, bx, (const char*)ACT, (const char*)(ws + WS_WDN1), (size_t)256 * DFF * 2, (size_t)256 * DFF * 2, ((REPMASK >> 15) & 1) ? REPN : 1};
        EpiResid E{X, X + (size_t)TCTX * D, X, MOD1 + 5 * D};
        pg8::gemm_phase<EpiResid, SchedDense, PG8_SP2, 0>(lds, DFF, DFF, DFF / 64, (size_t)128 * DFF * 2, (size_t)128 * DFF * 2, S, E);
    }
    SEAM(15);
    if (IN(16)) REPS(16) phase_final_norm(X, a.in[29], vcu, G);
#undef IN
#undef SEAM
}

extern "C" void kernel_launch(void* const* d_in, const int* in_sizes, int n_in, void* d_out, int out_size, void* d_ws, size_t ws_size, hipStream_t stream) {
    static int grid = 0;
    if (grid == 0) {
        if (n_in != 30 || ws_size < WS_END) { fprintf(stderr, "kernel_launch: need 30 inputs and %zu bytes of workspace (got %d, %zu)\n", (size_t)WS_END, n_in, ws_size); grid = -1; return; }
        int dev = 0, cus = 0, per_cu = 0;
        if (hipGetDevice(&dev) != hipSuccess || hipDeviceGetAttribute(&cus, hipDeviceAttributeMultiprocessorCount, dev) != hipSuccess) { grid = -1; return; }
        if (hipFuncSetAttribute((const void*)mk_fwd, hipFuncAttributeMaxDynamicSharedMemorySize, LDS_BYTES) != hipSuccess) { fprintf(stderr, "kernel_launch: hipFuncSetAttribute failed\n"); grid = -1; return; }
        if (hipOccupancyMaxActiveBlocksPerMultiprocessor(&per_cu, (const void*)mk_fwd, NT, LDS_BYTES) != hipSuccess || per_cu < 1) { fprintf(stderr, "kernel_launch: occupancy query says %d blocks per CU\n", per_cu); grid = -1; return; }
        grid = cus;
    }
    if (grid < 0) return;
    if (hipMemsetAsync((char*)d_ws + WS_CTL, 0, 65536, stream) != hipSuccess) { fprintf(stderr, "kernel_launch: hipMemsetAsync failed\n"); return; }
    Args a{};
    for (int i = 0; i < 30; ++i) a.in[i] = (const float*)d_in[i];
    a.out = (float*)d_out; a.ws = (unsigned char*)d_ws;
#if MK_FUSED
    a.ph_lo = 0; a.ph_hi = NPH;
    void* args[] = {&a};
    hipError_t e = hipLaunchCooperativeKernel((const void*)mk_fwd, dim3(grid), dim3(NT), args, LDS_BYTES, stream);
    if (e != hipSuccess) fprintf(stderr, "cooperative launch failed: %s (grid %d)\n", hipGetErrorString(e), grid);
#else
    for (int p = 0; p < NPH; ++p) {
        a.ph_lo = p; a.ph_hi = p + 1;
        void* args[] = {&a};
        hipError_t e = hipLaunchCooperativeKernel((const void*)mk_fwd, dim3(grid), dim3(NT), args, LDS_BYTES, stream);
        if (e != hipSuccess) { fprintf(stderr, "launch %d failed: %s (grid %d)\n", p, hipGetErrorString(e), grid); break; }
    }
#endif
}
```

Baseline: 2.761 ms.

## Overlap weight conversion and DFT table setup with early GEMM phases

```diff
diff --git a/kernel.hip b/kernel.hip
--- a/kernel.hip
+++ b/kernel.hip
@@ -325,11 +325,11 @@
         for (int bj = 0; bj < 2; ++bj)
 #pragma unroll
             for (int n = 0; n < 2; ++n) {
-                const float* wp = cw + bj * DFF + wcol0 + 4 * n;
-                const f32x4 w0 = *(const f32x4*)wp, w1 = *(const f32x4*)(wp + DFF2), w2 = *(const f32x4*)(wp + 2 * DFF2), bb = *(const f32x4*)(cb + bj * DFF + wcol0 + 4 * n);
+                const float* wp = cw + bj * DFF + wcol0 + 4 * n; const float* bp = cb + bj * DFF + wcol0 + 4 * n;
                 f32x4 hv = *(const LAS f32x4*)(other + ((bj * 2 + n) * 4 + fq) * 4); if (!ctx) hv = (f32x4){0.f, 0.f, 0.f, 0.f};
 #pragma unroll
                 for (int e = 0; e < 4; ++e) {
+                    const float w0 = wp[e], w1 = wp[DFF2 + e], w2 = wp[2 * DFF2 + e], bb = bp[e];
                     float x[8];
 #pragma unroll
                     for (int j = 0; j < 8; ++j) x[j] = acc[j >> 2][bj][j & 3][n][e];
@@ -339,9 +339,10 @@
 #pragma unroll
                     for (int j = 0; j < 8; ++j) {
                         const float xm = j == 0 ? left : x[j - 1], xp = j == 7 ? right : x[j + 1];
-                        acc[j >> 2][bj][j & 3][n][e] = w0[e] * xm + w1[e] * x[j] + w2[e] * xp + bb[e];
+                        acc[j >> 2][bj][j & 3][n][e] = w0 * xm + w1 * x[j] + w2 * xp + bb;
                     }
                 }
+                asm volatile("" ::: "memory");
             }
 #pragma unroll
         for (int ai = 0; ai < 2; ++ai)
@@ -353,6 +354,7 @@
                 for (int e = 0; e < 4; ++e) { o0[e] = silu_f(acc[ai][0][m][0][e]) * acc[ai][1][m][0][e]; o1[e] = silu_f(acc[ai][0][m][1][e]) * acc[ai][1][m][1][e]; }
                 u32x4 w; w.x = pk2(o0[0], o0[1]); w.y = pk2(o0[2], o0[3]); w.z = pk2(o1[0], o1[1]); w.w = pk2(o1[2], o1[3]);
                 *(u32x4*)(ACT + (size_t)tok * DFF + wcol0) = w;
+                asm volatile("" ::: "memory");
             }
     }
 };
@@ -394,36 +396,85 @@
 };
 
 struct Args { const float* in[30]; float* out; unsigned char* ws; int ph_lo, ph_hi; };
-
-__device__ __forceinline__ void p0_transpose_item(const float* W, int K, int N, bf16_t* WT, LAS float* scr, int item, int lane, int up) {
-    const int nblk = N / 32, kb = item / nblk, nb = item % nblk, k0 = 64 * kb, n0 = 32 * nb;
-#pragma unroll 8
-    for (int i = 0; i < 32; ++i) { const int kk = 2 * i + (lane >> 5); scr[kk * 33 + (lane & 31)] = W[(size_t)(k0 + kk) * N + n0 + (lane & 31)]; }
+typedef const __attribute__((address_space(4))) Args* KA;
+__device__ __forceinline__ KA kargs() { auto kp = __builtin_amdgcn_kernarg_segment_ptr(); asm volatile("" : "+s"(kp)); return (KA)kp; }
+
+struct CvtSrc { const float* W; bf16_t* WT; int K, N, up, item; };
+__device__ __forceinline__ void cvt_load(const CvtSrc& c, int lane, f32x4 (&r)[16]) {
+    const int nblk = c.N / 64, kb = c.item / nblk, nb = c.item % nblk, k0 = 64 * kb, n0 = 64 * nb;
+    const int cc = lane & 15, q = lane >> 4;
+#pragma unroll
+    for (int i = 0; i < 16; ++i) { const int kk = 8 * (i >> 1) + 2 * q + (i & 1); r[i] = *(const f32x4*)(c.W + (size_t)(k0 + kk) * c.N + n0 + 4 * cc); }
+}
+__device__ __forceinline__ void cvt_store(const CvtSrc& c, int lane, const f32x4 (&r)[16], LAS unsigned* scr) {
+    const int nblk = c.N / 64, kb = c.item / nblk, nb = c.item % nblk, k0 = 64 * kb, n0 = 64 * nb;
+    const int cc = lane & 15, q = lane >> 4;
+#pragma unroll
+    for (int ip = 0; ip < 8; ++ip)
+#pragma unroll
+        for (int e = 0; e < 4; ++e) scr[(4 * cc + e) * 33 + 4 * ip + q] = pk2(r[2 * ip][e], r[2 * ip + 1][e]);
     LDS_WAIT(); asm volatile("" ::: "memory");
-    const int c = lane & 7;
-#pragma unroll
-    for (int j = 0; j < 4; ++j) { const int n = (lane >> 3) + 8 * j; const LAS float* s = scr + (8 * c) * 33 + n;
-        u32x4 o; o.x = pk2(s[0 * 33], s[1 * 33]); o.y = pk2(s[2 * 33], s[3 * 33]); o.z = pk2(s[4 * 33], s[5 * 33]); o.w = pk2(s[6 * 33], s[7 * 33]);
+    const int c8 = lane & 7;
+#pragma unroll
+    for (int j = 0; j < 8; ++j) { const int n = (lane >> 3) + 8 * j; const LAS unsigned* sp = scr + n * 33 + 4 * c8;
+        u32x4 o; o.x = sp[0]; o.y = sp[1]; o.z = sp[2]; o.w = sp[3];
         int nn = n0 + n;
-        if (up) { const int bjj = nn >= DFF ? 1 : 0, cgc = nn - bjj * DFF; nn = (cgc >> 7) * 256 + bjj * 128 + (cgc & 127); }
-        *(u32x4*)(WT + (size_t)nn * K + k0 + 8 * c) = o; }
+        if (c.up) { const int bjj = nn >= DFF ? 1 : 0, cgc = nn - bjj * DFF; nn = (cgc >> 7) * 256 + bjj * 128 + (cgc & 127); }
+        *(u32x4*)(c.WT + (size_t)nn * c.K + k0 + 8 * c8) = o; }
     LDS_WAIT(); asm volatile("" ::: "memory");
 }
-__device__ __forceinline__ void phase_prologue(const Args& a, LAS unsigned char* lds, int vcu, int G) {
+__device__ __forceinline__ bool cvt_pick(KA a, int set, int it, CvtSrc& c) {
+    unsigned char* ws = a->ws;
+    constexpr int I_IN = 32 * (INW / 64), I_O = 32 * (D / 64), I_UP = 32 * (DFF2 / 64), I_DN = (DFF / 64) * (D / 64);
+    if (set == 0) { if (it >= I_IN) return false; c.W = a->in[8]; c.WT = (bf16_t*)(ws + WS_WIN); c.K = D; c.N = INW; c.up = 0; c.item = it; return true; }
+    if (it >= I_O + I_UP + I_DN) return false;
+    int r = it;
+    if (r < I_O) { c.W = a->in[set == 1 ? 14 : 23]; c.WT = (bf16_t*)(ws + (set == 1 ? WS_WOUT0 : WS_WOUT1)); c.K = D; c.N = D; c.up = 0; c.item = r; return true; } r -= I_O;
+    if (r < I_UP) { c.W = a->in[set == 1 ? 16 : 25]; c.WT = (bf16_t*)(ws + (set == 1 ? WS_WUP0 : WS_WUP1)); c.K = D; c.N = DFF2; c.up = 1; c.item = r; return true; } r -= I_UP;
+    c.W = a->in[set == 1 ? 19 : 28]; c.WT = (bf16_t*)(ws + (set == 1 ? WS_WDN0 : WS_WDN1)); c.K = DFF; c.N = D; c.up = 0; c.item = r; return true;
+}
+__device__ __forceinline__ void convert_set(KA a, LAS unsigned char* lds, int set, int gw, int NGW, int i0 = 0, int i1 = 1 << 30) {
+    const int lane = threadIdx.x & 63, wave = __builtin_amdgcn_readfirstlane(threadIdx.x >> 6);
+    LAS unsigned* scr = (LAS unsigned*)(lds + wave * 8448);
+    CvtSrc cur, nxt; f32x4 r0[16], r1[16];
+    int it = i0 + gw;
+    if (it >= i1 || !cvt_pick(a, set, it, cur)) return;
+    cvt_load(cur, lane, r0);
+    for (;;) {
+        it += NGW; const bool h1 = it < i1 && cvt_pick(a, set, it, nxt);
+        if (h1) cvt_load(nxt, lane, r1);
+        cvt_store(cur, lane, r0, scr);
+        if (!h1) break;
+        it += NGW; const bool h2 = it < i1 && cvt_pick(a, set, it, cur);
+        if (h2) cvt_load(cur, lane, r0);
+        cvt_store(nxt, lane, r1, scr);
+        if (!h2) break;
+    }
+}
+__device__ __forceinline__ void dft_tables(unsigned char* ws, int gt, int GT) {
+    bf16_t* DC = (bf16_t*)(ws + WS_DFTC); bf16_t* D256 = (bf16_t*)(ws + WS_DFT256); bf16_t* D1024 = (bf16_t*)(ws + WS_DFT1024);
+    for (int i = gt; i < 1024 * 512; i += GT) { const int r = i >> 9, k = i & 511, c = r & 511; const float ang = 2.0f * (float)((c * k) & 511) * (1.0f / 512.0f);
+        const float v = (r < 512 ? cospif(ang) : sinpif(ang)) * 0.04419417382415922f; DC[i] = (bf16_t)f2bf(v); }
+    for (int i = gt; i < 256 * 512; i += GT) { const int p = i >> 9, k = i & 511, n = k & 255; const float ang = 2.0f * (float)((p * n) & 255) * (1.0f / 256.0f);
+        const float v = (k < 256 ? cospif(ang) : -sinpif(ang)) * 0.0625f; D256[i] = (bf16_t)f2bf(v); }
+    for (int i = gt; i < 1024 * 2048; i += GT) { const int p = i >> 11, k = i & 2047, n = k & 1023; const float ang = 2.0f * (float)((p * n) & 1023) * (1.0f / 1024.0f);
+        const float v = (k < 1024 ? cospif(ang) : -sinpif(ang)) * 0.03125f; D1024[i] = (bf16_t)f2bf(v); }
+}
+__device__ __forceinline__ void phase_prologue(KA a, LAS unsigned char* lds, int vcu, int G) {
     const int tid = threadIdx.x, lane = tid & 63, wave = __builtin_amdgcn_readfirstlane(tid >> 6);
-    unsigned char* ws = a.ws;
+    unsigned char* ws = a->ws;
     __syncthreads();
     if (vcu < 192) {
         const int l = vcu / 96, n0 = (vcu % 96) * 128;
-        const float* Wm = a.in[l ? 20 : 5]; const float* bm = a.in[l ? 21 : 6];
+        const float* Wm = a->in[l ? 20 : 5]; const float* bm = a->in[l ? 21 : 6];
         LAS float* S = (LAS float*)lds;
-        for (int i = tid; i < 2048 * 9; i += NT) { const int k = i / 9, bi = i % 9; const float cv = bi == 0 ? a.in[4][k] : a.in[3][(bi - 1) * 2048 + k]; S[k * 12 + bi] = silu_f(cv); }
+        for (int i = tid; i < 2048 * 9; i += NT) { const int k = i / 9, bi = i % 9; const float cv = bi == 0 ? a->in[4][k] : a->in[3][(bi - 1) * 2048 + k]; S[k * 12 + bi] = silu_f(cv); }
         __syncthreads();
         const int l4 = tid & 31, rg = tid >> 5;
         f32x4 accm[9];
 #pragma unroll
         for (int bi = 0; bi < 9; ++bi) accm[bi] = (f32x4){0.f, 0.f, 0.f, 0.f};
-#pragma unroll 4
+#pragma unroll 8
         for (int kk = 0; kk < 128; ++kk) {
             const int k = rg + 16 * kk;
             const f32x4 w = *(const f32x4*)(Wm + (size_t)k * 12288 + n0 + 4 * l4);
@@ -443,32 +494,10 @@
             MOD[(size_t)bi * 12288 + n0 + n] = s; }
         __syncthreads();
     }
-    {
-        const int gt = vcu * NT + tid, GT = G * NT;
-        bf16_t* DC = (bf16_t*)(ws + WS_DFTC); bf16_t* D256 = (bf16_t*)(ws + WS_DFT256); bf16_t* D1024 = (bf16_t*)(ws + WS_DFT1024);
-        for (int i = gt; i < 1024 * 512; i += GT) { const int r = i >> 9, k = i & 511, c = r & 511; const float ang = 2.0f * (float)((c * k) & 511) * (1.0f / 512.0f);
-            const float v = (r < 512 ? cospif(ang) : sinpif(ang)) * 0.04419417382415922f; DC[i] = (bf16_t)f2bf(v); }
-        for (int i = gt; i < 256 * 512; i += GT) { const int p = i >> 9, k = i & 511, n = k & 255; const float ang = 2.0f * (float)((p * n) & 255) * (1.0f / 256.0f);
-            const float v = (k < 256 ? cospif(ang) : -sinpif(ang)) * 0.0625f; D256[i] = (bf16_t)f2bf(v); }
-        for (int i = gt; i < 1024 * 2048; i += GT) { const int p = i >> 11, k = i & 2047, n = k & 1023; const float ang = 2.0f * (float)((p * n) & 1023) * (1.0f / 1024.0f);
-            const float v = (k < 1024 ? cospif(ang) : -sinpif(ang)) * 0.03125f; D1024[i] = (bf16_t)f2bf(v); }
-    }
-    {
-        LAS float* scr = (LAS float*)(lds + wave * 8448);
-        const int gw = vcu * 8 + wave, NGW = G * 8;
-        constexpr int I_IN = 32 * (INW / 32), I_O = 32 * (D / 32), I_UP = 32 * (DFF2 / 32), I_DN = (DFF / 64) * (D / 32);
-        constexpr int NITEMS = I_IN + 2 * I_O + 2 * I_UP + 2 * I_DN;
-        for (int it = gw; it < NITEMS; it += NGW) {
-            int r = it;
-            if (r < I_IN) { p0_transpose_item(a.in[8], D, INW, (bf16_t*)(ws + WS_WIN), scr, r, lane, 0); continue; } r -= I_IN;
-            if (r < I_O) { p0_transpose_item(a.in[14], D, D, (bf16_t*)(ws + WS_WOUT0), scr, r, lane, 0); continue; } r -= I_O;
-            if (r < I_O) { p0_transpose_item(a.in[23], D, D, (bf16_t*)(ws + WS_WOUT1), scr, r, lane, 0); continue; } r -= I_O;
-            if (r < I_UP) { p0_transpose_item(a.in[16], D, DFF2, (bf16_t*)(ws + WS_WUP0), scr, r, lane, 1); continue; } r -= I_UP;
-            if (r < I_UP) { p0_transpose_item(a.in[25], D, DFF2, (bf16_t*)(ws + WS_WUP1), scr, r, lane, 1); continue; } r -= I_UP;
-            if (r < I_DN) { p0_transpose_item(a.in[19], DFF, D, (bf16_t*)(ws + WS_WDN0), scr, r, lane, 0); continue; } r -= I_DN;
-            p0_transpose_item(a.in[28], DFF, D, (bf16_t*)(ws + WS_WDN1), scr, r, lane, 0);
-        }
-    }
+    __syncthreads();
+    if (G == 256) { if (vcu >= 192) convert_set(a, lds, 0, (vcu - 192) * 8 + wave, 64 * 8); }
+    else convert_set(a, lds, 0, vcu * 8 + wave, G * 8);
+    if (G != 256) { convert_set(a, lds, 1, vcu * 8 + wave, G * 8); convert_set(a, lds, 2, vcu * 8 + wave, G * 8); dft_tables(ws, vcu * NT + tid, G * NT); }
 }
 
 __device__ __forceinline__ void phase_norm_mod(const float* x0, const float* x1, const float* nw, const float* sh, const float* sc, bf16_t* H, int vcu, int G) {
@@ -510,9 +539,9 @@
 constexpr int SC_QS = 0, SC_KS = SC_QS + 64 * P128 * 2, SC_QI = SC_KS + 64 * P128 * 2, SC_KO = SC_QI + 64 * P128 * 2, SC_VT = SC_KO + 128 * P64 * 2,
               SC_SC = SC_VT + 128 * P64 * 2, SC_ST = SC_SC + 64 * P64 * 2, SC_TOT = SC_ST + 128 * P128 * 2, SC_DEC = SC_TOT + 4 * 128 * 4, SC_END = SC_DEC + 128 * 4;
 static_assert(SC_END <= LDS_BYTES, "scan LDS");
-__device__ __forceinline__ void scan_item(const Args& a, LAS unsigned char* lds, int seqbase, int N, int b_state, int h, int dir, bool ctx, int b_out) {
+__device__ __forceinline__ void scan_item(KA a, LAS unsigned char* lds, int seqbase, int N, int b_state, int h, int dir, bool ctx, int b_out) {
     const int tid = threadIdx.x, lane = tid & 63, w = __builtin_amdgcn_readfirstlane(tid >> 6), fr = lane & 15, fq = lane >> 4;
-    unsigned char* ws = a.ws;
+    unsigned char* ws = a->ws;
     const bf16_t* Qg = (const bf16_t*)(ws + WS_Q) + h * 128; const bf16_t* Vg = (const bf16_t*)(ws + WS_V) + h * 128;
     const float* LFg = (const float*)(ws + WS_LF) + dir * 1024 + h * 128;
     float* Og = (float*)(ws + (dir ? WS_OB : WS_OF)) + h * 128;
@@ -525,7 +554,7 @@
 #pragma unroll
         for (int kt = 0; kt < 8; ++kt) accS[kt] = (f32x4){0.f, 0.f, 0.f, 0.f};
     } else {
-        const float* s0 = a.in[2] + ((size_t)(b_state * 2 + dir) * 8 + h) * 16384;
+        const float* s0 = a->in[2] + ((size_t)(b_state * 2 + dir) * 8 + h) * 16384;
 #pragma unroll
         for (int kt = 0; kt < 8; ++kt)
 #pragma unroll
@@ -540,24 +569,25 @@
 #pragma unroll
         for (int ii = 0; ii < 16; ++ii) {
             const int i = 64 * c + 16 * seg + ii; const int tok = seqbase + (dir ? N - 1 - i : i);
-            lf[ii] = LFg[(size_t)tok * 2048 + ch]; qv[ii] = bf2f(Qg[(size_t)tok * 1024 + ch]); vv16[ii] = Vg[(size_t)tok * 1024 + ch];
-        }
-        float bcs[16]; float run = 0.f;
-#pragma unroll
-        for (int ii = 0; ii < 16; ++ii) { run += lf[ii]; bcs[ii] = run; }
+            lf[ii] = LFg[(unsigned)tok * 2048u + (unsigned)ch]; qv[ii] = bf2f(Qg[(unsigned)tok * 1024u + (unsigned)ch]); vv16[ii] = Vg[(unsigned)tok * 1024u + (unsigned)ch];
+        }
+        float run = 0.f;
+#pragma unroll
+        for (int ii = 0; ii < 16; ++ii) run += lf[ii];
         TOT[seg * 128 + ch] = run;
         __syncthreads();
         const float t0 = TOT[ch], t1 = TOT[128 + ch], t2 = TOT[256 + ch], t3 = TOT[384 + ch];
         const float offs = seg == 0 ? 0.f : seg == 1 ? t0 : seg == 2 ? t0 + t1 : t0 + t1 + t2;
         const float ref = t0 + t1, blast = (t0 + t1) + (t2 + t3);
         if (seg == 0) DEC[ch] = __expf(blast);
+        float brun = offs;
         unsigned kow[8], vtw[8];
 #pragma unroll
         for (int ii = 0; ii < 16; ii += 2) {
             float ko2[2];
 #pragma unroll
             for (int d = 0; d < 2; ++d) {
-                const int i2 = ii + d, i = 16 * seg + i2; const float b = bcs[i2] + offs; const float kf = 1.0f - __expf(lf[i2]);
+                const int i2 = ii + d, i = 16 * seg + i2; brun += lf[i2]; const float b = brun; const float kf = 1.0f - __expf(lf[i2]);
                 QS[i * P128 + ch] = (bf16_t)f2bf(qv[i2] * __expf(b - ref));
                 KS[i * P128 + ch] = (bf16_t)f2bf(kf * __expf(ref - b));
                 QI[i * P128 + ch] = (bf16_t)f2bf(qv[i2] * __expf(b));
@@ -620,7 +650,7 @@
         for (int kt = 0; kt < 8; ++kt) { u32x2 p; p.x = pk2(accS[kt][0], accS[kt][1]); p.y = pk2(accS[kt][2], accS[kt][3]); *(LAS u32x2*)(ST + (16 * w + fr) * P128 + 16 * kt + 4 * fq) = p; }
     }
     if (ctx) {
-        float* so = a.out + (size_t)T * D + ((size_t)(b_out * 2 + dir) * 8 + h) * 16384;
+        float* so = a->out + (size_t)T * D + ((size_t)(b_out * 2 + dir) * 8 + h) * 16384;
 #pragma unroll
         for (int kt = 0; kt < 8; ++kt)
 #pragma unroll
@@ -630,14 +660,14 @@
 
 constexpr int MB_WS = 0, MB_BV = 128 * P128 * 2, MB_END = MB_BV + 256 * P128 * 2;
 static_assert(MB_END <= LDS_BYTES, "mixer-B LDS");
-__device__ __forceinline__ void mixb_item(const Args& a, LAS unsigned char* lds, int cbk, int g) {
+__device__ __forceinline__ void mixb_item(KA a, LAS unsigned char* lds, int cbk, int g) {
     const int tid = threadIdx.x, lane = tid & 63, w = __builtin_amdgcn_readfirstlane(tid >> 6), fr = lane & 15, fq = lane >> 4;
-    unsigned char* ws = a.ws;
+    unsigned char* ws = a->ws;
     LAS bf16_t* WSl = (LAS bf16_t*)(lds + MB_WS); LAS bf16_t* BV = (LAS bf16_t*)(lds + MB_BV);
     const bf16_t* VVg = (const bf16_t*)(ws + WS_VV) + (size_t)cbk * 128 * 1024 + g * 256;
     const bf16_t* Ug = (const bf16_t*)(ws + WS_U) + (size_t)cbk * 128 * 1024 + g * 256;
     bf16_t* CAT = (bf16_t*)(ws + WS_CAT) + (size_t)cbk * 128 * D + 1024 + g * 256;
-    const float* wsg = a.in[12] + (size_t)g * 16384; const float* vn = a.in[11] + g * 256; const float* bsg = a.in[13] + g * 128;
+    const float* wsg = a->in[12] + (size_t)g * 16384; const float* vn = a->in[11] + g * 256; const float* bsg = a->in[13] + g * 128;
     __syncthreads();
 #pragma unroll
     for (int j = 0; j < 8; ++j) { const int idx = (tid + j * NT) * 4, p = idx >> 7, q = idx & 127; const f32x4 v = *(const f32x4*)(wsg + idx);
@@ -686,26 +716,26 @@
             *(u32x2*)(CAT + (size_t)p * D + c) = o; }
     }
 }
-__device__ __forceinline__ void mixer_work(const Args& a, LAS unsigned char* lds, int it) {
+__device__ __forceinline__ void mixer_work(KA a, LAS unsigned char* lds, int it) {
     if (it < 128) { const int s = it >> 4, h = (it >> 1) & 7, dir = it & 1; scan_item(a, lds, TCTX + 1024 * s, 1024, s, h, dir, false, 0); }
     else if (it < 384) { const int j = it - 128, s = j >> 4, h = (j >> 1) & 7, dir = j & 1; scan_item(a, lds, 256 * s, 256, 0, h, dir, true, s); }
     else { const int j = it - 384; mixb_item(a, lds, j >> 2, j & 3); }
 }
-__device__ __forceinline__ void phase_mixers(const Args& a, LAS unsigned char* lds, int vcu, int G) {
+__device__ __forceinline__ void phase_mixers(KA a, LAS unsigned char* lds, int vcu, int G) {
     if (G == 256) {
         const int j = vcu - 128, n = vcu < 128 ? 1 : 5;
         for (int q = 0; q < n; ++q) { const int it = vcu < 128 ? vcu : (q < 2 ? 128 + 2 * j + q : 384 + 3 * j + (q - 2)); mixer_work(a, lds, it); }
     } else { for (int it = vcu; it < 768; it += G) mixer_work(a, lds, it); }
 }
-__device__ __forceinline__ void phase_finalize_a(const Args& a, int vcu, int G) {
+__device__ __forceinline__ void phase_finalize_a(KA a, int vcu, int G) {
     const int lane = threadIdx.x & 63, wave = __builtin_amdgcn_readfirstlane(threadIdx.x >> 6);
     const int gw = vcu * 8 + wave, NGW = G * 8;
-    unsigned char* ws = a.ws;
+    unsigned char* ws = a->ws;
     const float* OF = (const float*)(ws + WS_OF); const float* OB = (const float*)(ws + WS_OB); const bf16_t* GA = (const bf16_t*)(ws + WS_GA); bf16_t* CAT = (bf16_t*)(ws + WS_CAT);
     const int col = (lane >> 3) * 128 + (lane & 7) * 16, vc = (lane & 7) * 16;
     f32x4 gn[4];
 #pragma unroll
-    for (int j = 0; j < 4; ++j) gn[j] = *(const f32x4*)(a.in[10] + vc + 4 * j);
+    for (int j = 0; j < 4; ++j) gn[j] = *(const f32x4*)(a->in[10] + vc + 4 * j);
     for (int row = gw; row < T; row += NGW) {
         f32x4 v[4]; float ss = 0.f;
 #pragma unroll
@@ -787,23 +817,30 @@
 }
 
 #ifndef PG8_SP2
+#ifndef PG8_SP2
 #define PG8_SP2 true
 #endif
-__global__ void __launch_bounds__(NT, 2) mk_fwd(Args a) {
+#endif
+__global__ void __launch_bounds__(NT, 2) mk_fwd(Args a_) {
+    KA a = kargs();
     extern __shared__ __attribute__((aligned(16))) unsigned char lds_raw[];
     LAS unsigned char* lds = (LAS unsigned char*)lds_raw;
     cg::grid_group grid = cg::this_grid();
     const int G = gridDim.x, bx = blockIdx.x;
     const int vcu = (G % 8 == 0) ? (bx % 8) * (G / 8) + bx / 8 : bx;
-    unsigned char* ws = a.ws;
-    const int lo = a.ph_lo, hi = a.ph_hi;
+#define ws (a->ws)
+    const int lo = a->ph_lo, hi = a->ph_hi;
     if (threadIdx.x < 16) ((LAS unsigned*)(lds + LDS_MISC))[threadIdx.x] = 0u;
     __syncthreads();
     (void)xcd_barrier_post((unsigned*)(ws + WS_CTL), (volatile LAS unsigned*)(lds + LDS_MISC));
     if (lo == -12345) grid.sync();
-    float* X = a.out;
-    const float* MOD0 = (const float*)(ws + WS_MOD); const float* MOD1 = MOD0 + 9 * 12288;
-    bf16_t* Hb = (bf16_t*)(ws + WS_H); bf16_t* CAT = (bf16_t*)(ws + WS_CAT); bf16_t* ACT = (bf16_t*)(ws + WS_ACT); bf16_t* PQT = (bf16_t*)(ws + WS_PQT);
+#define X (a->out)
+#define MOD0 ((const float*)(ws + WS_MOD))
+#define MOD1 (MOD0 + 9 * 12288)
+#define Hb ((bf16_t*)(ws + WS_H))
+#define CAT ((bf16_t*)(ws + WS_CAT))
+#define ACT ((bf16_t*)(ws + WS_ACT))
+#define PQT ((bf16_t*)(ws + WS_PQT))
 #ifndef PHMASK
 #define PHMASK 0x1FFFF
 #endif
@@ -815,16 +852,24 @@
 #define REPN 2
 #endif
 #define REPS(k) for (int rep_ = 0; rep_ < (((REPMASK >> (k)) & 1) ? REPN : 1); ++rep_)
-#define SEAM(k) do { if (IN(k) && IN((k) + 1)) { XcdBarrier b_; b_.bar = (unsigned*)(a.ws + WS_CTL); b_.x = xb_xcc_id(); b_.st = (volatile LAS unsigned*)(lds + LDS_MISC); xcd_barrier(b_); } } while (0)
+#define SEAM(k) do { if (IN(k) && IN((k) + 1)) { XcdBarrier b_; b_.bar = (unsigned*)(ws + WS_CTL); b_.x = xb_xcc_id(); b_.st = (volatile LAS unsigned*)(lds + LDS_MISC); xcd_barrier(b_); } a = kargs(); } while (0)
 
     if (IN(0)) REPS(0) phase_prologue(a, lds, vcu, G);
     SEAM(0);
-    if (IN(1)) REPS(1) phase_norm_mod(a.in[0], a.in[1], a.in[7], MOD0, MOD0 + D, Hb, vcu, G);
+    if (IN(1)) REPS(1) phase_norm_mod(a->in[0], a->in[1], a->in[7], MOD0, MOD0 + D, Hb, vcu, G);
     SEAM(1);
     if (IN(2)) {
-        SchedDense S{48, INW / 256, G, bx, (const char*)Hb, (const char*)(ws + WS_WIN), (size_t)256 * D * 2, (size_t)256 * D * 2, ((REPMASK >> 2) & 1) ? REPN : 1};
-        EpiInProj E{(bf16_t*)(ws + WS_Q), (bf16_t*)(ws + WS_V), (bf16_t*)(ws + WS_GA), (bf16_t*)(ws + WS_U), (bf16_t*)(ws + WS_VV), (float*)(ws + WS_LF), a.in[9]};
-        pg8::gemm_phase<EpiInProj, SchedDense, PG8_SP2, 0>(lds, D, D, D / 64, (size_t)128 * D * 2, (size_t)128 * D * 2, S, E);
+        const int GG = G == 256 ? 224 : G;
+        if (bx < GG) {
+            SchedDense S{48, INW / 256, GG, bx, (const char*)Hb, (const char*)(ws + WS_WIN), (size_t)256 * D * 2, (size_t)256 * D * 2, ((REPMASK >> 2) & 1) ? REPN : 1};
+            EpiInProj E{(bf16_t*)(ws + WS_Q), (bf16_t*)(ws + WS_V), (bf16_t*)(ws + WS_GA), (bf16_t*)(ws + WS_U), (bf16_t*)(ws + WS_VV), (float*)(ws + WS_LF), a->in[9]};
+            pg8::gemm_phase<EpiInProj, SchedDense, PG8_SP2, 0>(lds, D, D, D / 64, (size_t)128 * D * 2, (size_t)128 * D * 2, S, E);
+        } else {
+            const int hw = (bx - GG) * 8 + __builtin_amdgcn_readfirstlane(threadIdx.x >> 6);
+            convert_set(a, lds, 1, hw, (G - GG) * 8);
+            convert_set(a, lds, 2, hw, (G - GG) * 8, 0, 4096);
+            dft_tables(ws, (bx - GG) * NT + threadIdx.x, (G - GG) * NT);
+        }
     }
     SEAM(2);
     if (IN(3)) REPS(3) phase_mixers(a, lds, vcu, G);
@@ -833,16 +878,19 @@
     SEAM(4);
     if (IN(5)) {
         SchedDense S{48, 8, G, bx, (const char*)CAT, (const char*)(ws + WS_WOUT0), (size_t)256 * D * 2, (size_t)256 * D * 2, ((REPMASK >> 5) & 1) ? REPN : 1};
-        EpiResid E{a.in[0], a.in[1], X, MOD0 + 2 * D};
+        EpiResid E{a->in[0], a->in[1], X, MOD0 + 2 * D};
         pg8::gemm_phase<EpiResid, SchedDense, PG8_SP2, 0>(lds, D, D, D / 64, (size_t)128 * D * 2, (size_t)128 * D * 2, S, E);
     }
     SEAM(5);
-    if (IN(6)) REPS(6) phase_norm_mod(X, X + (size_t)TCTX * D, a.in[15], MOD0 + 3 * D, MOD0 + 4 * D, Hb, vcu, G);
+    if (IN(6)) REPS(6) phase_norm_mod(X, X + (size_t)TCTX * D, a->in[15], MOD0 + 3 * D, MOD0 + 4 * D, Hb, vcu, G);
     SEAM(6);
     if (IN(7)) {
-        SchedDense S{48, DFF / 128, G, bx, (const char*)Hb, (const char*)(ws + WS_WUP0), (size_t)256 * D * 2, (size_t)256 * D * 2, ((REPMASK >> 7) & 1) ? REPN : 1};
-        EpiConv E{ACT, a.in[17], a.in[18], (LAS float*)(lds + LDS_XCH)};
-        pg8::gemm_phase<EpiConv, SchedDense, PG8_SP2, 1>(lds, D, D, D / 64, (size_t)4 * D * 2, (size_t)128 * D * 2, S, E);
+        const int GG = G == 256 ? 240 : G;
+        if (bx < GG) {
+            SchedDense S{48, DFF / 128, GG, bx, (const char*)Hb, (const char*)(ws + WS_WUP0), (size_t)256 * D * 2, (size_t)256 * D * 2, ((REPMASK >> 7) & 1) ? REPN : 1};
+            EpiConv E{ACT, a->in[17], a->in[18], (LAS float*)(lds + LDS_XCH)};
+            pg8::gemm_phase<EpiConv, SchedDense, PG8_SP2, 1>(lds, D, D, D / 64, (size_t)4 * D * 2, (size_t)128 * D * 2, S, E);
+        } else convert_set(a, lds, 2, (bx - GG) * 8 + __builtin_amdgcn_readfirstlane(threadIdx.x >> 6), (G - GG) * 8, 4096);
     }
     SEAM(7);
     if (IN(8)) {
@@ -851,7 +899,7 @@
         pg8::gemm_phase<EpiResid, SchedDense, PG8_SP2, 0>(lds, DFF, DFF, DFF / 64, (size_t)128 * DFF * 2, (size_t)128 * DFF * 2, S, E);
     }
     SEAM(8);
-    if (IN(9)) REPS(9) phase_norm_mod(X, X + (size_t)TCTX * D, a.in[22], MOD1, MOD1 + D, Hb, vcu, G);
+    if (IN(9)) REPS(9) phase_norm_mod(X, X + (size_t)TCTX * D, a->in[22], MOD1, MOD1 + D, Hb, vcu, G);
     SEAM(9);
     if (IN(10)) REPS(10) {
         SchedF1 S{G, bx, (const char*)(ws + WS_DFTC), (const char*)Hb};
@@ -872,11 +920,11 @@
         pg8::gemm_phase<EpiResid, SchedDense, PG8_SP2, 0>(lds, D, D, D / 64, (size_t)128 * D * 2, (size_t)128 * D * 2, S, E);
     }
     SEAM(12);
-    if (IN(13)) REPS(13) phase_norm_mod(X, X + (size_t)TCTX * D, a.in[24], MOD1 + 3 * D, MOD1 + 4 * D, Hb, vcu, G);
+    if (IN(13)) REPS(13) phase_norm_mod(X, X + (size_t)TCTX * D, a->in[24], MOD1 + 3 * D, MOD1 + 4 * D, Hb, vcu, G);
     SEAM(13);
     if (IN(14)) {
         SchedDense S{48, DFF / 128, G, bx, (const char*)Hb, (const char*)(ws + WS_WUP1), (size_t)256 * D * 2, (size_t)256 * D * 2, ((REPMASK >> 14) & 1) ? REPN : 1};
-        EpiConv E{ACT, a.in[26], a.in[27], (LAS float*)(lds + LDS_XCH)};
+        EpiConv E{ACT, a->in[26], a->in[27], (LAS float*)(lds + LDS_XCH)};
         pg8::gemm_phase<EpiConv, SchedDense, PG8_SP2, 1>(lds, D, D, D / 64, (size_t)4 * D * 2, (size_t)128 * D * 2, S, E);
     }
     SEAM(14);
@@ -886,9 +934,17 @@
         pg8::gemm_phase<EpiResid, SchedDense, PG8_SP2, 0>(lds, DFF, DFF, DFF / 64, (size_t)128 * DFF * 2, (size_t)128 * DFF * 2, S, E);
     }
     SEAM(15);
-    if (IN(16)) REPS(16) phase_final_norm(X, a.in[29], vcu, G);
+    if (IN(16)) REPS(16) phase_final_norm(X, a->in[29], vcu, G);
 #undef IN
 #undef SEAM
+#undef ws
+#undef X
+#undef MOD0
+#undef MOD1
+#undef Hb
+#undef CAT
+#undef ACT
+#undef PQT
 }
 
 extern "C" void kernel_launch(void* const* d_in, const int* in_sizes, int n_in, void* d_out, int out_size, void* d_ws, size_t ws_size, hipStream_t stream) {
```

After: 2.674 ms. 3.2% less time.
